# Kernel optimization log

Hardware: AMD Instinct MI355X
Metric: run time of the kernel (lower is better)

## Reference

```python
"""Hybrid decoder layer (Hymba-style parallel head groups) with macaron SwiGLU FFNs.

One layer computes, on the residual stream x (BATCH, SEQ, D_MODEL):
  x = x + 1/2 * SwiGLU_1(RMSNorm(x))                          macaron half-step FFN
  h = RMSNorm(x); u = h @ W_in (single combined projection, columns split by group)
  x = x + W_out [ GLA_group(u) ; MoBA_group(u) ]               parallel head groups
  x = x + CrossAttn(RMSNorm(x), RMSNorm(mem))                  4-head memory read
  x = x + 1/2 * SwiGLU_2(RMSNorm(x))                          macaron half-step FFN
Inputs: x (BATCH, SEQ, D_MODEL), mem (BATCH, 256, D_MODEL), per-layer weights with a
leading DEPTH axis. Output: (BATCH, SEQ, D_MODEL).
"""
import jax, jax.numpy as jnp
from jax import lax

D_MODEL = 2048
BATCH = 2
SEQ = 4096
DEPTH = 1

MEM_LEN = 256
EPS = 1e-6
NEG_INF = -1e30
D_FF = 5632
MIX_WIDTH = D_MODEL
GLA_WIDTH = MIX_WIDTH // 2
MOBA_WIDTH = MIX_WIDTH - GLA_WIDTH
GLA_HEADS = 4
GLA_DV = GLA_WIDTH // GLA_HEADS
GLA_DK = GLA_DV // 2
GLA_QK = GLA_HEADS * GLA_DK
GLA_GATE_RANK = 16
GLA_GATE_TAU = 16.0
GLA_CHUNK = 64
MOBA_DH = 128
MOBA_HEADS = MOBA_WIDTH // MOBA_DH
MOBA_BLOCK = 256
MOBA_TOPK = 3
MOBA_QCHUNK = 32
XATTN_HEADS = 4
XATTN_DH = 128
XATTN_WIDTH = XATTN_HEADS * XATTN_DH
IN_SPLITS = (GLA_QK, GLA_QK, GLA_WIDTH, GLA_WIDTH, GLA_GATE_RANK, MOBA_WIDTH, MOBA_WIDTH, MOBA_WIDTH)
W_IN_COLS = sum(IN_SPLITS)


def rms_norm(x, g):
    xf = x.astype(jnp.float32)
    y = xf * lax.rsqrt(jnp.mean(xf * xf, axis=-1, keepdims=True) + EPS)
    return (y * g.astype(jnp.float32)).astype(x.dtype)


def swiglu(h, w_gate, w_up, w_down):
    return (jax.nn.silu(h @ w_gate) * (h @ w_up)) @ w_down


def split_offsets(sizes):
    offs, acc = [], 0
    for s in sizes[:-1]:
        acc += s
        offs.append(acc)
    return offs


def gla_group(q, k, v, r, gate_lr, w_gate2, b_gate2, g_out):
    """Chunked gated linear attention. q,k: (B,T,H,dk); v,r: (B,T,H,dv); gate_lr: (B,T,R).
    S_t = diag(alpha_t) S_{t-1} + k_t v_t^T ; o_t = q_t S_t."""
    B, T, H, dk = q.shape
    dv = v.shape[-1]
    C = GLA_CHUNK
    N = T // C
    log_a = jax.nn.log_sigmoid((gate_lr @ w_gate2 + b_gate2).astype(jnp.float32)) / GLA_GATE_TAU
    log_a = log_a.reshape(B, T, H, dk)

    def chunks(a):
        return a.astype(jnp.float32).reshape(B, N, C, H, -1).transpose(0, 3, 1, 2, 4)

    qc = chunks(q) * (dk ** -0.5)
    kc, vc, ac = chunks(k), chunks(v), chunks(log_a)
    bcum = jnp.cumsum(ac, axis=3)
    b_last = bcum[:, :, :, -1:, :]
    q_dec = qc * jnp.exp(bcum)
    k_inv = kc * jnp.exp(-bcum)
    k_tail = kc * jnp.exp(b_last - bcum)
    causal = jnp.tril(jnp.ones((C, C), dtype=bool))
    att = jnp.where(causal, jnp.einsum('bhnid,bhnjd->bhnij', q_dec, k_inv), 0.0)
    o_intra = jnp.einsum('bhnij,bhnjv->bhniv', att, vc)
    upd = jnp.einsum('bhncd,bhncv->bhndv', k_tail, vc)
    decay = jnp.exp(b_last[:, :, :, 0, :])

    def step(S, inp):
        u, dcy = inp
        return dcy[..., None] * S + u, S

    S0 = jnp.zeros((B, H, dk, dv), jnp.float32)
    _, S_prev = lax.scan(step, S0, (jnp.moveaxis(upd, 2, 0), jnp.moveaxis(decay, 2, 0)))
    S_prev = jnp.moveaxis(S_prev, 0, 2)
    o_inter = jnp.einsum('bhncd,bhndv->bhncv', q_dec, S_prev)
    o = (o_intra + o_inter).transpose(0, 2, 3, 1, 4).reshape(B, T, H, dv)
    o = rms_norm(o, g_out) * jax.nn.silu(r.astype(jnp.float32))
    return o.reshape(B, T, H * dv).astype(q.dtype)


def moba_group(q, k, v, g_q, g_k):
    """Block-sparse causal attention with learned block choice (MoBA), QK-norm, NoPE.
    q,k,v: (B,T,H,dh) -> (B,T,H*dh)."""
    B, T, H, dh = q.shape
    BS, QC = MOBA_BLOCK, MOBA_QCHUNK
    NB = -(-T // BS)
    Tp = NB * BS
    n_sel = min(MOBA_TOPK, NB)
    scale = dh ** -0.5
    qh = rms_norm(q, g_q).transpose(0, 2, 1, 3)
    kh = rms_norm(k, g_k).transpose(0, 2, 1, 3)
    vh = v.transpose(0, 2, 1, 3)
    pad = ((0, 0), (0, 0), (0, Tp - T), (0, 0))
    kb = jnp.pad(kh, pad).reshape(B, H, NB, BS, dh)
    vb = jnp.pad(vh, pad).reshape(B, H, NB, BS, dh)
    k_mean = jnp.mean(kb, axis=3)
    qblk = jnp.arange(T) // BS
    gate = jnp.einsum('bhtd,bhnd->bhtn', qh, k_mean).astype(jnp.float32)
    past = jnp.arange(NB)[None, :] < qblk[:, None]
    gate = jnp.where(past, gate, NEG_INF)
    _, idx = lax.top_k(gate, n_sel)
    valid = idx < qblk[None, None, :, None]

    NQ = T // QC

    def qchunks(a):
        return jnp.moveaxis(a.reshape((B, H, NQ, QC) + a.shape[3:]), 2, 0)

    bi = jnp.arange(B)[:, None, None, None]
    hi = jnp.arange(H)[None, :, None, None]

    def one_chunk(args):
        q_c, idx_c, valid_c, c = args
        k_g = kb[bi, hi, idx_c]
        v_g = vb[bi, hi, idx_c]
        s_past = jnp.einsum('bhqd,bhqjkd->bhqjk', q_c, k_g).astype(jnp.float32) * scale
        s_past = jnp.where(valid_c[..., None], s_past, NEG_INF).reshape(B, H, QC, n_sel * BS)
        blk = (c * QC) // BS
        k_own = lax.dynamic_index_in_dim(kb, blk, axis=2, keepdims=False)
        v_own = lax.dynamic_index_in_dim(vb, blk, axis=2, keepdims=False)
        q_pos = c * QC + jnp.arange(QC)
        k_pos = blk * BS + jnp.arange(BS)
        s_own = jnp.einsum('bhqd,bhkd->bhqk', q_c, k_own).astype(jnp.float32) * scale
        s_own = jnp.where(k_pos[None, :] <= q_pos[:, None], s_own, NEG_INF)
        p = jax.nn.softmax(jnp.concatenate([s_past, s_own], axis=-1), axis=-1).astype(v_g.dtype)
        p_past = p[..., :n_sel * BS].reshape(B, H, QC, n_sel, BS)
        return (jnp.einsum('bhqjk,bhqjkd->bhqd', p_past, v_g)
                + jnp.einsum('bhqk,bhkd->bhqd', p[..., n_sel * BS:], v_own))

    out = lax.map(one_chunk, (qchunks(qh), qchunks(idx), qchunks(valid), jnp.arange(NQ)))
    out = jnp.moveaxis(out, 0, 2).reshape(B, H, T, dh)
    return out.transpose(0, 2, 1, 3).reshape(B, T, H * dh)


def memory_cross_attn(h, mem_n, w_q, w_kv, w_o, g_q, g_k):
    B, T, _ = h.shape
    M = mem_n.shape[1]
    q = rms_norm((h @ w_q).reshape(B, T, XATTN_HEADS, XATTN_DH), g_q)
    kv = (mem_n @ w_kv).reshape(B, M, 2, XATTN_HEADS, XATTN_DH)
    k = rms_norm(kv[:, :, 0], g_k)
    v = kv[:, :, 1]
    s = jnp.einsum('bthd,bmhd->bhtm', q, k).astype(jnp.float32) * (XATTN_DH ** -0.5)
    p = jax.nn.softmax(s, axis=-1).astype(v.dtype)
    o = jnp.einsum('bhtm,bmhd->bthd', p, v).reshape(B, T, XATTN_WIDTH)
    return o @ w_o


def setup_inputs(seed: int = 0) -> dict:
    key = jax.random.key(seed)
    ks = jax.random.split(key, 32)
    L = DEPTH

    def w(k, shape, fan_in):
        return jax.random.normal(k, shape, jnp.float32) * (fan_in ** -0.5)

    def gain(k, shape):
        return 1.0 + 0.05 * jax.random.normal(k, shape, jnp.float32)

    return {
        "x": jax.random.normal(ks[0], (BATCH, SEQ, D_MODEL), jnp.float32),
        "mem": jax.random.normal(ks[1], (BATCH, MEM_LEN, D_MODEL), jnp.float32),
        "ffn1_norm": gain(ks[2], (L, D_MODEL)),
        "ffn1_w_gate": w(ks[3], (L, D_MODEL, D_FF), D_MODEL),
        "ffn1_w_up": w(ks[4], (L, D_MODEL, D_FF), D_MODEL),
        "ffn1_w_down": w(ks[5], (L, D_FF, D_MODEL), D_FF),
        "mix_norm": gain(ks[6], (L, D_MODEL)),
        "w_in": w(ks[7], (L, D_MODEL, W_IN_COLS), D_MODEL),
        "gla_w_gate2": w(ks[8], (L, GLA_GATE_RANK, GLA_QK), GLA_GATE_RANK),
        "gla_b_gate2": 0.1 * jax.random.normal(ks[9], (L, GLA_QK), jnp.float32),
        "gla_out_norm": gain(ks[10], (L, GLA_DV)),
        "moba_q_norm": gain(ks[11], (L, MOBA_DH)),
        "moba_k_norm": gain(ks[12], (L, MOBA_DH)),
        "w_out": w(ks[13], (L, MIX_WIDTH, D_MODEL), MIX_WIDTH),
        "xattn_norm": gain(ks[14], (L, D_MODEL)),
        "mem_norm": gain(ks[15], (L, D_MODEL)),
        "xattn_w_q": w(ks[16], (L, D_MODEL, XATTN_WIDTH), D_MODEL),
        "xattn_w_kv": w(ks[17], (L, D_MODEL, 2 * XATTN_WIDTH), D_MODEL),
        "xattn_w_o": w(ks[18], (L, XATTN_WIDTH, D_MODEL), XATTN_WIDTH),
        "xattn_q_norm": gain(ks[19], (L, XATTN_DH)),
        "xattn_k_norm": gain(ks[20], (L, XATTN_DH)),
        "ffn2_norm": gain(ks[21], (L, D_MODEL)),
        "ffn2_w_gate": w(ks[22], (L, D_MODEL, D_FF), D_MODEL),
        "ffn2_w_up": w(ks[23], (L, D_MODEL, D_FF), D_MODEL),
        "ffn2_w_down": w(ks[24], (L, D_FF, D_MODEL), D_FF),
    }


def reference(x, mem, ffn1_norm, ffn1_w_gate, ffn1_w_up, ffn1_w_down, mix_norm, w_in,
              gla_w_gate2, gla_b_gate2, gla_out_norm, moba_q_norm, moba_k_norm, w_out,
              xattn_norm, mem_norm, xattn_w_q, xattn_w_kv, xattn_w_o, xattn_q_norm,
              xattn_k_norm, ffn2_norm, ffn2_w_gate, ffn2_w_up, ffn2_w_down):
    B, T, _ = x.shape
    offs = split_offsets(IN_SPLITS)
    for l in range(DEPTH):
        x = x + 0.5 * swiglu(rms_norm(x, ffn1_norm[l]), ffn1_w_gate[l], ffn1_w_up[l], ffn1_w_down[l])
        h = rms_norm(x, mix_norm[l])
        u = h @ w_in[l]
        g_q, g_k, g_v, g_r, g_lr, m_q, m_k, m_v = jnp.split(u, offs, axis=-1)
        o_gla = gla_group(g_q.reshape(B, T, GLA_HEADS, GLA_DK), g_k.reshape(B, T, GLA_HEADS, GLA_DK),
                          g_v.reshape(B, T, GLA_HEADS, GLA_DV), g_r.reshape(B, T, GLA_HEADS, GLA_DV),
                          g_lr, gla_w_gate2[l], gla_b_gate2[l], gla_out_norm[l])
        o_moba = moba_group(m_q.reshape(B, T, MOBA_HEADS, MOBA_DH), m_k.reshape(B, T, MOBA_HEADS, MOBA_DH),
                            m_v.reshape(B, T, MOBA_HEADS, MOBA_DH), moba_q_norm[l], moba_k_norm[l])
        x = x + jnp.concatenate([o_gla, o_moba], axis=-1) @ w_out[l]
        x = x + memory_cross_attn(rms_norm(x, xattn_norm[l]), rms_norm(mem, mem_norm[l]),
                                  xattn_w_q[l], xattn_w_kv[l], xattn_w_o[l],
                                  xattn_q_norm[l], xattn_k_norm[l])
        x = x + 0.5 * swiglu(rms_norm(x, ffn2_norm[l]), ffn2_w_gate[l], ffn2_w_up[l], ffn2_w_down[l])
    return x
```

## Files before the change

### kernel.hip

```cpp
#include <hip/hip_runtime.h>
#include <hip/hip_cooperative_groups.h>
#include <cstdio>
#include <cstdint>
namespace cg = cooperative_groups;
namespace pg8 {
#define PG8_LAS __attribute__((address_space(3)))
typedef unsigned short bf16_t;
typedef short bf16x8 __attribute__((ext_vector_type(8)));
typedef float f32x4 __attribute__((ext_vector_type(4)));
typedef unsigned u32x4 __attribute__((ext_vector_type(4)));
constexpr int BM = 256, BK = 64, HALF = 128, HTB = HALF * BK * 2  , STAGE_BYTES = 8 * HTB, NXCD = 8, WGM = 8;

__host__ __device__ __forceinline__ int lds_byte(int r, int c) { const int st = (r >> 4) * 2 + (c >> 5), rr = r & 15, cc = c & 31, ob = rr * 64 + cc * 2; return st * 1024 + (ob ^ (((ob >> 9) & 1) << 5)); }
__host__ __device__ __forceinline__ void stage_rc(int b, int& R, int& C) { const int st = b / 1024, sb = b % 1024, swz = sb ^ (((sb >> 9) & 1) << 5); R = (st >> 1) * 16 + swz / 64; C = (st & 1) * 32 + (swz % 64) / 2; }
__host__ __device__ __forceinline__ int perm32(int rho) { const int n = rho >> 4, i = rho & 15; return 8 * (i >> 2) + 4 * n + (i & 3); }

struct Unit { int pm, pn; };
struct Gemm { const bf16_t* A; const bf16_t* Bt; int M, N, K; };

struct StaticOrder {
    int nM, nN, nwg, G, c;
    __host__ __device__ void init(int M, int N, int G_, int c_) { nM = M / BM; nN = N / BM; nwg = nM * nN; G = G_; c = c_; }
    __host__ __device__ bool next(int i, Unit& u) const {
        const long L = (long)i * G + c; if (L >= nwg) return false;
        int wgid = (int)L; { const int q = nwg / NXCD, r = nwg % NXCD, xcd = wgid % NXCD, off = wgid / NXCD; wgid = (xcd < r ? xcd * (q + 1) : r * (q + 1) + (xcd - r) * q) + off; }
        const int nig = WGM * nN, gid = wgid / nig, fm = gid * WGM, gsz = (nM - fm) < WGM ? (nM - fm) : WGM;
        u.pm = fm + ((wgid % nig) % gsz); u.pn = (wgid % nig) / gsz; return true;
    }
    __device__ __forceinline__ void a_ready(const Unit&) const {}
    __device__ __forceinline__ void done(const Unit&) const {}
};


__device__ __forceinline__ unsigned cvt_pk_bf16(float lo, float hi) { unsigned r; asm volatile("v_cvt_pk_bf16_f32 %0, %1, %2" : "=v"(r) : "v"(lo), "v"(hi)); return r; }
typedef unsigned u32x2 __attribute__((ext_vector_type(2)));

__device__ __forceinline__ float row_rs(const float* SS, int row, int fq) {
    const f32x4* p = (const f32x4*)(SS + (size_t)row * 32 + fq * 8);
    const f32x4 a = p[0], b = p[1];
    float s = ((a[0] + a[1]) + (a[2] + a[3])) + ((b[0] + b[1]) + (b[2] + b[3]));
    s += __shfl_xor(s, 16); s += __shfl_xor(s, 32);
    return rsqrtf(s * (1.0f / 2048.0f) + 1e-6f);
}
__device__ __forceinline__ float silu_f(float g) { return g * __builtin_amdgcn_rcpf(1.0f + __expf(-g)); }

struct EpiSwiGLU {
    static constexpr bool PERM = true, AFTER_DRAIN = false;
    bf16_t* O; int ldc; const float* SS;
    __device__ __forceinline__ void operator()(const f32x4 (&acc)[2][2][4][2], const Unit& u, int wr, int wc, int fr, int fq) const {
        const int row0 = u.pm * BM + wr * 64 + fr, col0 = u.pn * HALF + wc * 32 + 8 * fq;
#pragma unroll
        for (int ai = 0; ai < 2; ++ai)
#pragma unroll
            for (int m = 0; m < 4; ++m) {
                const int row = row0 + ai * HALF + m * 16;
                const float rs = row_rs(SS, row, fq);
                float v[8];
#pragma unroll
                for (int n = 0; n < 2; ++n)
#pragma unroll
                    for (int j = 0; j < 4; ++j) { const float g = acc[ai][0][m][n][j] * rs, up = acc[ai][1][m][n][j] * rs; v[n * 4 + j] = silu_f(g) * up; }
                u32x4 w; w.x = cvt_pk_bf16(v[0], v[1]); w.y = cvt_pk_bf16(v[2], v[3]); w.z = cvt_pk_bf16(v[4], v[5]); w.w = cvt_pk_bf16(v[6], v[7]);
                *(u32x4*)(O + (size_t)row * ldc + col0) = w;
            }
    }
};

struct EpiResid {
    static constexpr bool PERM = false, AFTER_DRAIN = false;
    const float* base; float* out; int ldc; float alpha; bf16_t* XN; const float* gain; float* SS;
    __device__ __forceinline__ void operator()(const f32x4 (&acc)[2][2][4][2], const Unit& u, int wr, int wc, int fr, int fq) const {
        const int row0 = u.pm * BM + wr * 64 + fr, col0 = u.pn * BM + wc * 32 + 4 * fq;
#pragma unroll
        for (int ai = 0; ai < 2; ++ai)
#pragma unroll
            for (int m = 0; m < 4; ++m) {
                const int row = row0 + ai * HALF + m * 16; const size_t off = (size_t)row * ldc + col0; float ssq = 0.f;
#pragma unroll
                for (int bj = 0; bj < 2; ++bj)
#pragma unroll
                    for (int n = 0; n < 2; ++n) { const int c = bj * HALF + n * 16;
                        const f32x4 b = *(const f32x4*)(base + off + c); const f32x4 o = b + acc[ai][bj][m][n] * alpha;
                        *(f32x4*)(out + off + c) = o;
                        if (XN) { const f32x4 gv = *(const f32x4*)(gain + col0 + c); const f32x4 w = o * gv;
                            u32x2 pk; pk.x = cvt_pk_bf16(w[0], w[1]); pk.y = cvt_pk_bf16(w[2], w[3]); *(u32x2*)(XN + off + c) = pk;
                            ssq += (o[0] * o[0] + o[1] * o[1]) + (o[2] * o[2] + o[3] * o[3]); } }
                if (SS) { ssq += __shfl_xor(ssq, 16); ssq += __shfl_xor(ssq, 32); if (fq == 0) SS[(size_t)row * 32 + u.pn * 4 + wc] = ssq; }
                asm volatile("" ::: "memory");
            }
    }
};

template <bool LRX> struct EpiScale {
    static constexpr bool PERM = true, AFTER_DRAIN = false;
    bf16_t* O; int ldc; const float* SS; float* LR;
    __device__ __forceinline__ void operator()(const f32x4 (&acc)[2][2][4][2], const Unit& u, int wr, int wc, int fr, int fq) const {
        const int row0 = u.pm * BM + wr * 64 + fr, col0 = u.pn * BM + wc * 32 + 8 * fq;
#pragma unroll
        for (int ai = 0; ai < 2; ++ai)
#pragma unroll
            for (int m = 0; m < 4; ++m) {
                const int row = row0 + ai * HALF + m * 16;
                const float rs = SS ? row_rs(SS, row, fq) : 1.0f;
#pragma unroll
                for (int bj = 0; bj < 2; ++bj) { const f32x4 v0 = acc[ai][bj][m][0] * rs, v1 = acc[ai][bj][m][1] * rs;
                    u32x4 w; w.x = cvt_pk_bf16(v0[0], v0[1]); w.y = cvt_pk_bf16(v0[2], v0[3]); w.z = cvt_pk_bf16(v1[0], v1[1]); w.w = cvt_pk_bf16(v1[2], v1[3]);
                    *(u32x4*)(O + (size_t)row * ldc + col0 + bj * HALF) = w;
                    if (LRX) { if (u.pn == 12 && bj == 0 && wc == 0 && fq < 2) { *(f32x4*)(LR + (size_t)row * 16 + 8 * fq) = v0; *(f32x4*)(LR + (size_t)row * 16 + 8 * fq + 4) = v1; } } }
            }
    }
};
template <class Epi, class Sched, bool ALIGN_EPI = false, bool SP2 = false>
__device__ __forceinline__ void gemm_phase(PG8_LAS unsigned char* lds, const Gemm g, const Sched& S, const Epi& E) {
    const int tid = threadIdx.x, wid = __builtin_amdgcn_readfirstlane(tid >> 6), lane = tid & 63, wr = wid >> 2, wc = wid & 3, fr = lane & 15, fq = lane >> 4;
    const int K = g.K, nt = K / BK;
    unsigned voffA[2], voffB[2];
#pragma unroll
    for (int i = 0; i < 2; ++i) { int R, C; stage_rc(tid * 16 + i * 8192, R, C); const int Rb = Epi::PERM ? ((R & ~31) + perm32(R & 31)) : R;
        voffA[i] = (unsigned)(R * K + C) * 2u; voffB[i] = (unsigned)(Rb * K + C) * 2u; }
    const size_t kstep = (size_t)(BK * 2);
    const size_t hstep = (size_t)HALF * K * 2;
    const size_t tstep = 2 * hstep;
    const unsigned ldsw = (unsigned)wid * 1024u;
    const int aoff = lds_byte(wr * 64 + fr, fq * 8), boff = lds_byte(wc * 32 + fr, fq * 8);
#define PG8_SA(b, h) (((b) * 2 + (h)) * HTB)
#define PG8_SB(b, h) ((4 + (b) * 2 + (h)) * HTB)
#define PG8_STAGE(bufoff, gbase, voff) do { _Pragma("unroll") for (int _i = 0; _i < 2; ++_i) \
        __builtin_amdgcn_global_load_lds((const unsigned*)((const char*)(gbase) + (voff)[_i]), (PG8_LAS unsigned*)(lds + (bufoff) + ldsw + _i * 8192), 16, 0, 0); } while (0)
#define PG8_LDA(dst, b, h) do { _Pragma("unroll") for (int m = 0; m < 4; ++m) _Pragma("unroll") for (int k = 0; k < 2; ++k) dst[m][k] = *(const PG8_LAS bf16x8*)(lds + PG8_SA(b, h) + aoff + m * 2048 + k * 1024); } while (0)
#define PG8_LDB(dst, b, h) do { _Pragma("unroll") for (int n = 0; n < 2; ++n) _Pragma("unroll") for (int k = 0; k < 2; ++k) dst[n][k] = *(const PG8_LAS bf16x8*)(lds + PG8_SB(b, h) + boff + n * 2048 + k * 1024); } while (0)
#define PG8_MMA(ai, bj, At, Bt) do { __builtin_amdgcn_s_setprio(1); _Pragma("unroll") for (int m = 0; m < 4; ++m) _Pragma("unroll") for (int n = 0; n < 2; ++n) _Pragma("unroll") for (int k = 0; k < 2; ++k) \
        acc[ai][bj][m][n] = __builtin_amdgcn_mfma_f32_16x16x32_bf16(Bt[n][k], At[m][k], acc[ai][bj][m][n], 0, 0, 0); __builtin_amdgcn_s_setprio(0); } while (0)
#define PG8_WAIT_V(n) asm volatile("s_waitcnt vmcnt(" #n ")" ::: "memory")
#define PG8_WAIT_L(n) asm volatile("s_waitcnt lgkmcnt(" #n ")" ::: "memory")
#define PG8_BAR __builtin_amdgcn_s_barrier()
#define PG8_SCHED __builtin_amdgcn_sched_barrier(0)
    Unit cur, nxt; int ui = 0;
    if (!S.next(0, cur)) return;
    f32x4 acc[2][2][4][2];
#pragma unroll
    for (int a = 0; a < 2; ++a)
#pragma unroll
        for (int b = 0; b < 2; ++b)
#pragma unroll
            for (int m = 0; m < 4; ++m)
#pragma unroll
                for (int n = 0; n < 2; ++n) acc[a][b][m][n] = (f32x4){0.f, 0.f, 0.f, 0.f};
    bf16x8 At[4][2], B0[2][2], B1[2][2];
    const char* cA = (const char*)g.A + (size_t)cur.pm * tstep; const char* cB = (const char*)g.Bt + (size_t)cur.pn * tstep;
    S.a_ready(cur);
    if constexpr (SP2) {
        PG8_STAGE(PG8_SB(0, 0), cB, voffB); PG8_STAGE(PG8_SB(0, 1), cB + hstep, voffB); PG8_STAGE(PG8_SA(0, 0), cA, voffA); PG8_STAGE(PG8_SA(0, 1), cA + hstep, voffA);
        if (wr == 1) PG8_BAR;
        PG8_WAIT_V(2); PG8_BAR;
        PG8_STAGE(PG8_SB(1, 0), cB + kstep, voffB); PG8_STAGE(PG8_SA(1, 0), cA + kstep, voffA); PG8_STAGE(PG8_SB(1, 1), cB + hstep + kstep, voffB);
        PG8_WAIT_V(6); PG8_BAR;
    } else {
        PG8_STAGE(PG8_SB(0, 0), cB, voffB); PG8_STAGE(PG8_SA(0, 0), cA, voffA); PG8_STAGE(PG8_SB(0, 1), cB + hstep, voffB); PG8_STAGE(PG8_SA(0, 1), cA + hstep, voffA);
        if (wr == 1) PG8_BAR;
        PG8_WAIT_V(4); PG8_BAR;
        PG8_STAGE(PG8_SB(1, 0), cB + kstep, voffB); PG8_STAGE(PG8_SA(1, 0), cA + kstep, voffA); PG8_STAGE(PG8_SB(1, 1), cB + hstep + kstep, voffB);
        PG8_WAIT_V(6); PG8_BAR;
    }
    for (;;) {
        const bool has_next = S.next(ui + 1, nxt);
        const char* nA = has_next ? (const char*)g.A + (size_t)nxt.pm * tstep : cA; const char* nB = has_next ? (const char*)g.Bt + (size_t)nxt.pn * tstep : cB;
        for (int t = 0; t < nt; t += 2) {
            const bool last = (t == nt - 2);
            const char* a1 = cA + (size_t)(t + 1) * kstep;
            const char* a2 = last ? nA : cA + (size_t)(t + 2) * kstep; const char* b2 = last ? nB : cB + (size_t)(t + 2) * kstep;
            const char* a3 = a2 + kstep; const char* b3 = b2 + kstep;
            if (last && has_next) S.a_ready(nxt);
            if constexpr (SP2) {
            PG8_LDB(B0, 0, 0); PG8_LDB(B1, 0, 1); PG8_SCHED; PG8_LDA(At, 0, 0); PG8_STAGE(PG8_SA(1, 1), a1 + hstep, voffA);
            PG8_WAIT_V(8); PG8_WAIT_L(0); PG8_BAR; PG8_MMA(0, 0, At, B0); PG8_MMA(0, 1, At, B1); PG8_BAR; PG8_SCHED;
            PG8_LDA(At, 0, 1); PG8_STAGE(PG8_SB(0, 0), b2, voffB); PG8_STAGE(PG8_SB(0, 1), b2 + hstep, voffB); PG8_STAGE(PG8_SA(0, 0), a2, voffA);
            PG8_WAIT_V(8); PG8_WAIT_L(0); PG8_BAR; PG8_MMA(1, 0, At, B0); PG8_MMA(1, 1, At, B1); PG8_BAR; PG8_SCHED;
            PG8_LDB(B0, 1, 0); PG8_LDB(B1, 1, 1); PG8_SCHED; PG8_LDA(At, 1, 0); PG8_STAGE(PG8_SA(0, 1), a2 + hstep, voffA);
            PG8_WAIT_V(8); PG8_WAIT_L(0); PG8_BAR; PG8_MMA(0, 0, At, B0); PG8_MMA(0, 1, At, B1); PG8_BAR; PG8_SCHED;
            PG8_LDA(At, 1, 1); PG8_STAGE(PG8_SB(1, 0), b3, voffB); PG8_STAGE(PG8_SB(1, 1), b3 + hstep, voffB); PG8_STAGE(PG8_SA(1, 0), a3, voffA);
            PG8_WAIT_V(8); PG8_WAIT_L(0); PG8_BAR; PG8_MMA(1, 0, At, B0); PG8_MMA(1, 1, At, B1); PG8_BAR; PG8_SCHED;
            } else {
            PG8_LDB(B0, 0, 0); PG8_SCHED; PG8_LDA(At, 0, 0); PG8_STAGE(PG8_SA(1, 1), a1 + hstep, voffA);
            PG8_WAIT_L(8); PG8_BAR; PG8_WAIT_L(0); PG8_MMA(0, 0, At, B0); PG8_BAR; PG8_SCHED;
            PG8_LDB(B1, 0, 1); PG8_STAGE(PG8_SB(0, 0), b2, voffB);
            PG8_BAR; PG8_WAIT_L(0); PG8_MMA(0, 1, At, B1); PG8_BAR;
            PG8_LDA(At, 0, 1); PG8_STAGE(PG8_SA(0, 0), a2, voffA);
            PG8_BAR; PG8_WAIT_L(0); PG8_MMA(1, 0, At, B0); PG8_BAR; PG8_SCHED;
            PG8_STAGE(PG8_SB(0, 1), b2 + hstep, voffB);
            PG8_WAIT_V(6); PG8_BAR; PG8_MMA(1, 1, At, B1); PG8_BAR;
            PG8_LDB(B0, 1, 0); PG8_SCHED; PG8_LDA(At, 1, 0); PG8_STAGE(PG8_SA(0, 1), a2 + hstep, voffA);
            PG8_WAIT_L(8); PG8_BAR; PG8_WAIT_L(0); PG8_MMA(0, 0, At, B0); PG8_BAR; PG8_SCHED;
            PG8_LDB(B1, 1, 1); PG8_STAGE(PG8_SB(1, 0), b3, voffB);
            PG8_BAR; PG8_WAIT_L(0); PG8_MMA(0, 1, At, B1); PG8_BAR;
            PG8_LDA(At, 1, 1); PG8_STAGE(PG8_SA(1, 0), a3, voffA);
            PG8_BAR; PG8_WAIT_L(0); PG8_MMA(1, 0, At, B0); PG8_BAR; PG8_SCHED;
            PG8_STAGE(PG8_SB(1, 1), b3 + hstep, voffB);
            PG8_WAIT_V(6); PG8_BAR; PG8_MMA(1, 1, At, B1); PG8_BAR;
            }
        }
        if constexpr (ALIGN_EPI) { if (wr == 0) PG8_BAR; }
        if constexpr (!Epi::AFTER_DRAIN) { E(acc, cur, wr, wc, fr, fq); S.done(cur); }
        if (!has_next) break;
#pragma unroll
        for (int a = 0; a < 2; ++a)
#pragma unroll
            for (int b = 0; b < 2; ++b)
#pragma unroll
                for (int m = 0; m < 4; ++m)
#pragma unroll
                    for (int n = 0; n < 2; ++n) acc[a][b][m][n] = (f32x4){0.f, 0.f, 0.f, 0.f};
        cur = nxt; cA = nA; cB = nB; ++ui;
        if constexpr (ALIGN_EPI) { if (wr == 1) PG8_BAR; }
    }
    PG8_WAIT_V(0);
    if constexpr (!ALIGN_EPI) { if (wr == 0) PG8_BAR; }
    PG8_BAR;
    if constexpr (Epi::AFTER_DRAIN) { E.fused(acc, cur, wr, wc, fr, fq, lds, wid, lane); S.done(cur); }
#undef PG8_SA
#undef PG8_SB
#undef PG8_STAGE
#undef PG8_LDA
#undef PG8_LDB
#undef PG8_MMA
#undef PG8_WAIT_V
#undef PG8_WAIT_L
#undef PG8_BAR
#undef PG8_SCHED
}
}

constexpr int NWAVES = 8, NTHR = 512;
constexpr int B_ = 2, T_ = 4096, D_ = 2048, M_ = B_ * T_, FF_ = 5632, NGU = 2 * FF_, MEML = 256, MM_ = B_ * MEML;
constexpr int NIN = 6160, NINP = 6400;
constexpr int GQ_OFF = 0, GK_OFF = 512, GV_OFF = 1024, GR_OFF = 2048, MQ_OFF = 3072, MK_OFF = 4096, MV_OFF = 5120, NU = 6144;
constexpr float EPS = 1e-6f;
#ifndef MK_MULTI
#define MK_MULTI 0
#endif
#ifndef ANCHOR_GLA
#define ANCHOR_GLA 0
#endif
#ifndef ANCHOR_MOBA
#define ANCHOR_MOBA 0
#endif
#ifndef ANCHOR_XATTN
#define ANCHOR_XATTN 0
#endif
constexpr int NPH = 13;

constexpr size_t MiB = 1u << 20;
constexpr size_t WS_W1GU = 1 * MiB, WS_W1D = 45 * MiB, WS_W2GU = 67 * MiB, WS_W2D = 111 * MiB, WS_WIN = 133 * MiB, WS_WOUT = 158 * MiB,
                 WS_WQ = 166 * MiB, WS_WKV = 168 * MiB, WS_WO = 172 * MiB;
constexpr size_t WS_XN = 174 * MiB, WS_MEMN = 206 * MiB, WS_SS = 208 * MiB;
constexpr size_t WS_ACT = 209 * MiB;
constexpr size_t WS_XQ = WS_ACT, WS_XO = WS_ACT + 8 * MiB, WS_MKV = WS_ACT + 16 * MiB;
constexpr size_t WS_LR = 309 * MiB, WS_LA = 310 * MiB, WS_MIX = 326 * MiB, WS_KMEAN = 358 * MiB, WS_END = 359 * MiB;
constexpr int LDS_BYTES = 147456;

#define LAS __attribute__((address_space(3)))
typedef unsigned short bf16;
typedef unsigned v4u __attribute__((ext_vector_type(4)));
typedef unsigned v2u __attribute__((ext_vector_type(2)));
typedef float f32x4 __attribute__((ext_vector_type(4)));
typedef float f32x2 __attribute__((ext_vector_type(2)));
#define LDS_WAIT() asm volatile("s_waitcnt lgkmcnt(0)" ::: "memory")
__device__ __forceinline__ unsigned f2bf(float f) { unsigned u = __builtin_bit_cast(unsigned, f); return (u + 0x7fffu + ((u >> 16) & 1u)) >> 16; }
__device__ __forceinline__ unsigned pk2(float lo, float hi) { return f2bf(lo) | (f2bf(hi) << 16); }
__device__ __forceinline__ float bflo(unsigned u) { return __builtin_bit_cast(float, u << 16); }
__device__ __forceinline__ float bfhi(unsigned u) { return __builtin_bit_cast(float, u & 0xffff0000u); }
__device__ __forceinline__ float wave_sum(float v) {
#pragma unroll
    for (int o = 1; o < 64; o <<= 1) v += __shfl_xor(v, o);
    return v;
}


#ifndef ATT_NOMASK
#define ATT_NOMASK 0
#endif
#ifndef ATT_NOGATE
#define ATT_NOGATE 0
#endif
namespace att {
typedef unsigned short bf16;
using bf16x8 = __attribute__((ext_vector_type(8))) short;
using s16x4  = __attribute__((ext_vector_type(4))) short;
using f32x16 = __attribute__((ext_vector_type(16))) float;
using f32x4  = __attribute__((ext_vector_type(4))) float;
using u32x4  = __attribute__((ext_vector_type(4))) unsigned;
constexpr int   D = 128, NW = 8, QBLK = 32, KVBLK = 64;
constexpr float SCALE = 0.088388347648318440f;
constexpr float THR = 8.f;
constexpr size_t SHM_V = KVBLK * D * 2, SHM_K = KVBLK * D * 2, SHM_ATTN = 2 * SHM_V + 2 * SHM_K + NW * 64 * 4;
#define KSWZ(row, colB) ((row) * 256 + ((colB) ^ (((row) & 7) << 4)))
#define SBAR() __builtin_amdgcn_sched_barrier(0)
__device__ __forceinline__ int crow(int r, int hi) { return (r & 3) + 8 * (r >> 2) + 4 * hi; }
__device__ __forceinline__ unsigned cvtpk(float lo, float hi) { unsigned r; asm volatile("v_cvt_pk_bf16_f32 %0, %1, %2" : "=v"(r) : "v"(lo), "v"(hi)); return r; }
__device__ __forceinline__ float blo(unsigned u) { return __builtin_bit_cast(float, u << 16); }
__device__ __forceinline__ float bhi(unsigned u) { return __builtin_bit_cast(float, u & 0xffff0000u); }

__device__ __forceinline__ void partialSM(f32x16& p0, f32x16& p1, float& m_reg, float& mn, float& alpha) {
  constexpr float C = SCALE * 1.4426950408889634f;
  float pmax = p0[0]; for (int r = 1; r < 16; ++r) pmax = fmaxf(pmax, p0[r]); for (int r = 0; r < 16; ++r) pmax = fmaxf(pmax, p1[r]);
  { auto rr = __builtin_amdgcn_permlane32_swap(__float_as_uint(pmax), __float_as_uint(pmax), false, false);
    pmax = fmaxf(__uint_as_float(rr[0]), __uint_as_float(rr[1])); }
  if (__builtin_expect(__all(pmax - m_reg <= THR / SCALE), 1)) { mn = m_reg; alpha = 1.f; }
  else { mn = fmaxf(m_reg, pmax); alpha = __builtin_amdgcn_exp2f((m_reg - mn) * C); m_reg = mn; }
  float mnC = -mn * C;
  for (int r = 0; r < 16; ++r) p0[r] = fmaf(p0[r], C, mnC); for (int r = 0; r < 16; ++r) p1[r] = fmaf(p1[r], C, mnC);
  for (int r = 0; r < 16; ++r) p0[r] = __builtin_amdgcn_exp2f(p0[r]);
}
__device__ __forceinline__ void finishSM(f32x16& p0, f32x16& p1, float alpha, float& l_reg, bf16x8& pa0, bf16x8& pa1, bf16x8& pa2, bf16x8& pa3) {
  for (int r = 0; r < 16; ++r) p1[r] = __builtin_amdgcn_exp2f(p1[r]);
  float ps = 0; for (int r = 0; r < 16; ++r) ps += p0[r]; for (int r = 0; r < 16; ++r) ps += p1[r];
  { auto rr = __builtin_amdgcn_permlane32_swap(__float_as_uint(ps), __float_as_uint(ps), false, false);
    ps = __uint_as_float(rr[0]) + __uint_as_float(rr[1]); }
  l_reg = l_reg * alpha + ps;
#define PK4(P, BASE, OUT) do { unsigned a0 = cvtpk(P[BASE + 0], P[BASE + 1]), a1 = cvtpk(P[BASE + 2], P[BASE + 3]);   \
    unsigned b0 = cvtpk(P[BASE + 4], P[BASE + 5]), b1 = cvtpk(P[BASE + 6], P[BASE + 7]);                              \
    auto r0 = __builtin_amdgcn_permlane32_swap(a0, b0, false, false); auto r1 = __builtin_amdgcn_permlane32_swap(a1, b1, false, false); \
    u32x4 w = {r0[0], r1[0], r0[1], r1[1]}; OUT = *reinterpret_cast<bf16x8*>(&w); } while (0)
  PK4(p0, 0, pa0); PK4(p0, 8, pa1); PK4(p1, 0, pa2); PK4(p1, 8, pa3);
#undef PK4
}
__device__ __forceinline__ void qkt(f32x16& p0, f32x16& p1, const bf16* Ks, const bf16x8* qr, int r32, int hi) {
  p0 = f32x16{}; p1 = f32x16{};
  for (int d0 = 0; d0 < 8; ++d0) { int cb = (d0 * 16 + hi * 8) * 2;
    bf16x8 b0 = *reinterpret_cast<const bf16x8*>((const char*)Ks + KSWZ(r32, cb));
    bf16x8 b1 = *reinterpret_cast<const bf16x8*>((const char*)Ks + KSWZ(32 + r32, cb));
    p0 = __builtin_amdgcn_mfma_f32_32x32x16_bf16(b0, qr[d0], p0, 0, 0, 0);
    p1 = __builtin_amdgcn_mfma_f32_32x32x16_bf16(b1, qr[d0], p1, 0, 0, 0); }
}
__device__ __forceinline__ void qkt_l(f32x16& p0, f32x16& p1, const bf16* Ks, const char* Qs, int qrow, int r32, int hi) {
  p0 = f32x16{}; p1 = f32x16{};
  int qopq = 0; asm volatile("" : "+v"(qopq));
  for (int d0 = 0; d0 < 8; ++d0) { int cb = (d0 * 16 + hi * 8) * 2;
    bf16x8 b0 = *reinterpret_cast<const bf16x8*>((const char*)Ks + KSWZ(r32, cb));
    bf16x8 b1 = *reinterpret_cast<const bf16x8*>((const char*)Ks + KSWZ(32 + r32, cb));
    bf16x8 q = *reinterpret_cast<const bf16x8*>(Qs + qopq + KSWZ(qrow, cb));
    p0 = __builtin_amdgcn_mfma_f32_32x32x16_bf16(b0, q, p0, 0, 0, 0);
    p1 = __builtin_amdgcn_mfma_f32_32x32x16_bf16(b1, q, p1, 0, 0, 0); }
}
__device__ __forceinline__ int v_st(int k, int c) { const int kk = (k & ~0xC) | ((k & 4) << 1) | ((k & 8) >> 1); return ((kk >> 3) * 4 + (c >> 5)) * 512 + ((kk & 7) * 32 + (c & 31)) * 2; }
__device__ __forceinline__ int v_rd_base(int lane) { return ((lane & 3) << 3) | (((lane >> 2) & 3) << 6) | (((lane >> 4) & 1) << 5) | (((lane >> 5) & 1) << 8); }
constexpr int v_rd_off(int d0, int ks, int half) { return d0 * 512 + ks * 4096 + half * 2048; }
template <int OFF> __device__ __forceinline__ s16x4 tr_read(int vb) {
  s16x4 r; asm volatile("ds_read_b64_tr_b16 %0, %1 offset:%2" : "=&v"(r) : "v"(vb), "i"(OFF) : "memory"); return r;
}
template <int D0> __device__ __forceinline__ void pv_one(f32x16& od, int vb, bf16x8 pa0, bf16x8 pa1, bf16x8 pa2, bf16x8 pa3) {
  const s16x4 l0 = tr_read<v_rd_off(D0, 0, 0)>(vb), h0 = tr_read<v_rd_off(D0, 0, 1)>(vb), l1 = tr_read<v_rd_off(D0, 1, 0)>(vb), h1 = tr_read<v_rd_off(D0, 1, 1)>(vb);
  const s16x4 l2 = tr_read<v_rd_off(D0, 2, 0)>(vb), h2 = tr_read<v_rd_off(D0, 2, 1)>(vb), l3 = tr_read<v_rd_off(D0, 3, 0)>(vb), h3 = tr_read<v_rd_off(D0, 3, 1)>(vb);
  asm volatile("s_waitcnt lgkmcnt(0)" ::: "memory"); SBAR();
#define PK(L, H) (bf16x8){L[0], L[1], L[2], L[3], H[0], H[1], H[2], H[3]}
  od = __builtin_amdgcn_mfma_f32_32x32x16_bf16(pa0, PK(l0, h0), od, 0, 0, 0);
  od = __builtin_amdgcn_mfma_f32_32x32x16_bf16(pa1, PK(l1, h1), od, 0, 0, 0);
  od = __builtin_amdgcn_mfma_f32_32x32x16_bf16(pa2, PK(l2, h2), od, 0, 0, 0);
  od = __builtin_amdgcn_mfma_f32_32x32x16_bf16(pa3, PK(l3, h3), od, 0, 0, 0);
#undef PK
}
__device__ __forceinline__ void pv_d0(f32x16* o, int vb, bf16x8 pa0, bf16x8 pa1, bf16x8 pa2, bf16x8 pa3) {
  pv_one<0>(o[0], vb, pa0, pa1, pa2, pa3); pv_one<1>(o[1], vb, pa0, pa1, pa2, pa3); pv_one<2>(o[2], vb, pa0, pa1, pa2, pa3); pv_one<3>(o[3], vb, pa0, pa1, pa2, pa3);
}
__device__ __forceinline__ bf16x8 knorm8(bf16x8 v, const float* g) {
  const u32x4 w = *reinterpret_cast<const u32x4*>(&v);
  float f[8] = {blo(w.x), bhi(w.x), blo(w.y), bhi(w.y), blo(w.z), bhi(w.z), blo(w.w), bhi(w.w)};
  float ss = 0.f;
#pragma unroll
  for (int i = 0; i < 8; ++i) ss += f[i] * f[i];
  ss += __shfl_xor(ss, 1); ss += __shfl_xor(ss, 2); ss += __shfl_xor(ss, 4); ss += __shfl_xor(ss, 8);
  const float rs = rsqrtf(ss * (1.0f / 128.0f) + 1e-6f);
  u32x4 o = {cvtpk(f[0] * rs * g[0], f[1] * rs * g[1]), cvtpk(f[2] * rs * g[2], f[3] * rs * g[3]), cvtpk(f[4] * rs * g[4], f[5] * rs * g[5]), cvtpk(f[6] * rs * g[6], f[7] * rs * g[7])};
  return *reinterpret_cast<bf16x8*>(&o);
}

template <int LDQ, int LDK, int LDO, int MODE, int SD, int VOFFB, bool PIPE, bool QL>
__device__ __forceinline__ void attn_body(const bf16* __restrict__ Qb, const bf16* __restrict__ Kh, bf16* __restrict__ Ob, int seq, char* lds,
                                          const float* __restrict__ gq, const float* __restrict__ gk, const float* __restrict__ kmean, int qblk) {
  const int tid = threadIdx.x, wid = tid >> 6, lane = tid & 63, r32 = lane & 31, hi = lane >> 5;
  bf16* V_lds = (bf16*)lds; bf16* K_lds = (bf16*)(lds + 2 * SHM_V);
  float* ws = (float*)(lds + 2 * SHM_V + 2 * SHM_K) + wid * 64; float* li_l = ws; float* al_l = ws + 32;
  float m_reg = -1e30f, l_reg = 0; f32x16 o[4] = {}; bf16x8 qr[8];
  const bf16* Qw = Qb + (long)(wid * QBLK + r32) * LDQ + hi * 8;
#pragma unroll
  for (int d0 = 0; d0 < 8; ++d0) qr[d0] = *reinterpret_cast<const bf16x8*>(Qw + d0 * 16);
  unsigned sel = 0;
  if constexpr (MODE == 0) {
    float ss = 0.f;
#pragma unroll
    for (int d0 = 0; d0 < 8; ++d0) { const u32x4 w = *reinterpret_cast<const u32x4*>(&qr[d0]);
      const float f[8] = {blo(w.x), bhi(w.x), blo(w.y), bhi(w.y), blo(w.z), bhi(w.z), blo(w.w), bhi(w.w)};
#pragma unroll
      for (int i = 0; i < 8; ++i) ss += f[i] * f[i]; }
    ss += __shfl_xor(ss, 32);
    const float rs = rsqrtf(ss * (1.0f / 128.0f) + 1e-6f);
#pragma unroll
    for (int d0 = 0; d0 < 8; ++d0) { const u32x4 w = *reinterpret_cast<const u32x4*>(&qr[d0]);
      const f32x4 g0 = *reinterpret_cast<const f32x4*>(gq + d0 * 16 + hi * 8), g1 = *reinterpret_cast<const f32x4*>(gq + d0 * 16 + hi * 8 + 4);
      u32x4 ow = {cvtpk(blo(w.x) * rs * g0[0], bhi(w.x) * rs * g0[1]), cvtpk(blo(w.y) * rs * g0[2], bhi(w.y) * rs * g0[3]), cvtpk(blo(w.z) * rs * g1[0], bhi(w.z) * rs * g1[1]), cvtpk(blo(w.w) * rs * g1[2], bhi(w.w) * rs * g1[3])};
      qr[d0] = *reinterpret_cast<bf16x8*>(&ow); }
  }
  if constexpr (MODE == 1 && !ATT_NOGATE) {
    float* km_l = (float*)(lds + SHM_ATTN + 512 + 65536);
    *reinterpret_cast<f32x4*>(km_l + tid * 4) = *reinterpret_cast<const f32x4*>(kmean + tid * 4); __syncthreads();
    float b1 = -3e38f, b2 = -3e38f, b3 = -3e38f; int i1 = -1, i2 = -1, i3 = -1;
#pragma unroll 1
    for (int n = 0; n < qblk; ++n) { float acc = 0.f;
#pragma unroll
      for (int d0 = 0; d0 < 8; ++d0) { const u32x4 w = *reinterpret_cast<const u32x4*>(&qr[d0]); const float* kp = km_l + n * 128 + d0 * 16 + hi * 8;
        const f32x4 k0 = *reinterpret_cast<const f32x4*>(kp), k1 = *reinterpret_cast<const f32x4*>(kp + 4);
        acc += blo(w.x) * k0[0] + bhi(w.x) * k0[1] + blo(w.y) * k0[2] + bhi(w.y) * k0[3] + blo(w.z) * k1[0] + bhi(w.z) * k1[1] + blo(w.w) * k1[2] + bhi(w.w) * k1[3]; }
      acc += __shfl_xor(acc, 32);
      if (acc > b1) { b3 = b2; i3 = i2; b2 = b1; i2 = i1; b1 = acc; i1 = n; } else if (acc > b2) { b3 = b2; i3 = i2; b2 = acc; i2 = n; } else if (acc > b3) { b3 = acc; i3 = n; } }
    sel = (i1 >= 0 ? 1u << i1 : 0u) | (i2 >= 0 ? 1u << i2 : 0u) | (i3 >= 0 ? 1u << i3 : 0u);
    asm volatile("" : "+v"(sel));
  }
  const char* Q_lds = lds + SHM_ATTN + 512; const int qrow = wid * QBLK + r32;
  if constexpr (QL) {
#pragma unroll
    for (int d0 = 0; d0 < 8; ++d0) *reinterpret_cast<bf16x8*>((char*)Q_lds + KSWZ(qrow, (d0 * 16 + hi * 8) * 2)) = qr[d0];
  }
#define QKT(P0, P1, KS) do { if constexpr (QL) qkt_l(P0, P1, KS, Q_lds, qrow, r32, hi); else qkt(P0, P1, KS, qr, r32, hi); } while (0)
  const int sr = tid >> 4, sc = (tid & 15) * 8, vst0 = v_st(sr, sc), vst1 = v_st(32 + sr, sc);
  const float* gk_l = (const float*)(lds + SHM_ATTN);
  if constexpr (MODE == 0) { if (tid < 128) ((float*)(lds + SHM_ATTN))[tid] = gk[tid]; __syncthreads(); }
  const int vb0 = (int)(uintptr_t)V_lds + v_rd_base(lane);
  struct { bf16x8 vs0, vs1, ks0, ks1; } sr_[2];
  const unsigned toff = (unsigned)(sr * LDK + sc) * 2u;
#define SLOAD(i, k0) do { const char* kb_ = (const char*)Kh + (size_t)(k0) * (size_t)(LDK * 2); \
    sr_[i].vs0 = *reinterpret_cast<const bf16x8*>(kb_ + VOFFB + toff); sr_[i].vs1 = *reinterpret_cast<const bf16x8*>(kb_ + (VOFFB + 32 * LDK * 2) + toff); \
    sr_[i].ks0 = *reinterpret_cast<const bf16x8*>(kb_ + toff); sr_[i].ks1 = *reinterpret_cast<const bf16x8*>(kb_ + (32 * LDK * 2) + toff); } while (0)
#define KN(x) ((MODE == 0) ? knorm8((x), gk_l + sc) : (x))
#define SWRITE(b, i) do { *(bf16x8*)((char*)V_lds + (b) * SHM_V + vst0) = sr_[i].vs0;          \
    *(bf16x8*)((char*)V_lds + (b) * SHM_V + vst1) = sr_[i].vs1; int kc = sc * 2;               \
    *(bf16x8*)((char*)K_lds + (b) * SHM_K + KSWZ(sr, kc)) = KN(sr_[i].ks0);                       \
    *(bf16x8*)((char*)K_lds + (b) * SHM_K + KSWZ(32 + sr, kc)) = KN(sr_[i].ks1); } while (0)
#define SWAIT() do { if constexpr (SD == 2) asm volatile("s_waitcnt vmcnt(4)" ::: "memory"); else asm volatile("s_waitcnt vmcnt(0)" ::: "memory"); } while (0)
#define RESC(a) do { if (__any((a) < 1.f)) { if (hi == 0) al_l[r32] = (a); asm volatile("s_waitcnt lgkmcnt(0)" ::: "memory"); \
    for (int d = 0; d < 4; ++d) for (int r = 0; r < 16; ++r) o[d][r] *= al_l[crow(r, hi)]; } } while (0)
#define MASK(P0, P1, tile) do { if constexpr (MODE == 1 && !ATT_NOMASK) { const int nb_ = (tile) >> 2; const float ninf_ = -__builtin_inff(); \
    if (nb_ < qblk) { if (!((sel >> nb_) & 1u)) { for (int r = 0; r < 16; ++r) { P0[r] = ninf_; P1[r] = ninf_; } } } \
    else { const int thr_ = rowthr - ((tile) & 3) * 64;     \
      for (int r = 0; r < 16; ++r) { const int c_ = (r & 3) + 8 * (r >> 2); if (c_ > thr_) P0[r] = ninf_; if (c_ + 32 > thr_) P1[r] = ninf_; } } } } while (0)
  const int rowthr = wid * 32 + r32 - 4 * hi;
  const int NT = seq / KVBLK;
  if constexpr (PIPE) {
  f32x16 pA0, pA1, pB0, pB1; float mnA, mnB, alA, alB; bf16x8 pa0, pa1, pa2, pa3;
  constexpr int SE = 0, SO = SD - 1;
  SLOAD(SE, 0); asm volatile("s_waitcnt vmcnt(0)" ::: "memory"); SWRITE(0, SE); __syncthreads();
  QKT(pA0, pA1, K_lds); MASK(pA0, pA1, 0); partialSM(pA0, pA1, m_reg, mnA, alA);
  SLOAD(SO, KVBLK); if constexpr (SD == 2) { if (2 < NT) SLOAD(SE, 2 * KVBLK); }
  SWAIT(); SWRITE(1, SO); __syncthreads();
  for (int j = 1; j + 1 < NT; j += 2) {
    SBAR(); QKT(pB0, pB1, (bf16*)((char*)K_lds + SHM_K)); MASK(pB0, pB1, j);
    finishSM(pA0, pA1, alA, l_reg, pa0, pa1, pa2, pa3); SBAR();
    SLOAD(SO, (j + SD) * KVBLK); SBAR();
    pv_d0(o, vb0, pa0, pa1, pa2, pa3); partialSM(pB0, pB1, m_reg, mnB, alB);
    __syncthreads(); SWAIT(); SWRITE(0, SE);
    RESC(alB); __syncthreads();
    SBAR(); QKT(pA0, pA1, K_lds); MASK(pA0, pA1, j + 1);
    finishSM(pB0, pB1, alB, l_reg, pa0, pa1, pa2, pa3); SBAR();
    if (SD == 1 || j + 3 < NT) SLOAD(SE, (j + 1 + SD) * KVBLK); SBAR();
    pv_d0(o, vb0 + (int)SHM_V, pa0, pa1, pa2, pa3); partialSM(pA0, pA1, m_reg, mnA, alA);
    __syncthreads(); SWAIT(); SWRITE(1, SO);
    RESC(alA); __syncthreads();
  }
  SBAR(); QKT(pB0, pB1, (bf16*)((char*)K_lds + SHM_K)); MASK(pB0, pB1, NT - 1);
  finishSM(pA0, pA1, alA, l_reg, pa0, pa1, pa2, pa3); SBAR();
  pv_d0(o, vb0, pa0, pa1, pa2, pa3); partialSM(pB0, pB1, m_reg, mnB, alB);
  __syncthreads(); RESC(alB);
  finishSM(pB0, pB1, alB, l_reg, pa0, pa1, pa2, pa3); SBAR();
  pv_d0(o, vb0 + (int)SHM_V, pa0, pa1, pa2, pa3);
  } else {
    f32x16 p0, p1; float mn, al; bf16x8 pa0, pa1, pa2, pa3;
#define TILE(buf, t) do { SBAR(); QKT(p0, p1, (bf16*)((char*)K_lds + (buf) * SHM_K)); MASK(p0, p1, (t)); \
      partialSM(p0, p1, m_reg, mn, al); finishSM(p0, p1, al, l_reg, pa0, pa1, pa2, pa3); RESC(al); SBAR(); \
      pv_d0(o, vb0 + (buf) * (int)SHM_V, pa0, pa1, pa2, pa3); } while (0)
    SLOAD(0, 0); asm volatile("s_waitcnt vmcnt(0)" ::: "memory"); SWRITE(0, 0); __syncthreads();
    SLOAD(1, KVBLK);
#pragma unroll 1
    for (int t = 0; t < NT; t += 2) {
      if (t + 2 < NT) SLOAD(0, (t + 2) * KVBLK);
      TILE(0, t);
      SWRITE(1, 1); __syncthreads();
      if (t + 3 < NT) SLOAD(1, (t + 3) * KVBLK);
      TILE(1, t + 1);
      if (t + 2 < NT) SWRITE(0, 0);
      __syncthreads();
    }
#undef TILE
  }
  if (hi == 0) li_l[r32] = l_reg; asm volatile("s_waitcnt lgkmcnt(0)" ::: "memory");
  float rli[16];
#pragma unroll
  for (int r = 0; r < 16; ++r) rli[r] = __builtin_amdgcn_rcpf(li_l[crow(r, hi)]);
  bf16* Ow = Ob + (long)(wid * QBLK) * LDO;
#pragma unroll
  for (int r = 0; r < 16; ++r) { int orow = crow(r, hi);
    for (int d0 = 0; d0 < 4; ++d0) Ow[(long)orow * LDO + d0 * 32 + r32] = (bf16)(cvtpk(o[d0][r] * rli[r], 0.f) & 0xffffu); }
  __syncthreads();
#undef SLOAD
#undef KN
#undef SWRITE
#undef SWAIT
#undef RESC
#undef MASK
#undef QKT
}
#undef KSWZ
#undef SBAR
}
struct Args { const float* in[25]; float* out; unsigned char* ws; int lo1, hi1, lo2, hi2; };

__device__ __forceinline__ void transpose_item(const float* W, int K, int N, bf16* WT, int dst_row0, LAS float* scr, int k0, int n0, int lane) {
    const int nn = n0 + (lane & 31); const bool ok = nn < N;
#pragma unroll 8
    for (int i = 0; i < 32; ++i) { const int kk = 2 * i + (lane >> 5); scr[kk * 33 + (lane & 31)] = ok ? W[(size_t)(k0 + kk) * N + nn] : 0.f; }
    LDS_WAIT(); asm volatile("" ::: "memory");
    const int c = lane & 7;
#pragma unroll
    for (int j = 0; j < 4; ++j) { const int n = (lane >> 3) + 8 * j; const LAS float* s = scr + (8 * c) * 33 + n;
        v4u o; o.x = pk2(s[0 * 33], s[1 * 33]); o.y = pk2(s[2 * 33], s[3 * 33]); o.z = pk2(s[4 * 33], s[5 * 33]); o.w = pk2(s[6 * 33], s[7 * 33]);
        *(v4u*)(WT + (size_t)(dst_row0 + n) * K + k0 + 8 * c) = o; }
    LDS_WAIT(); asm volatile("" ::: "memory");
}

#define XB_TMO      128
#define XB_XCNT(j)  (256  + 64 * (j))
#define XB_XSUB(j)  (1280 + 64 * (j))
#define XB_XGEN(j)  (2304 + 64 * (j))
#define XB_TOP      3328
#define XB_TOPGEN   3392
#define XCD_BAR_WORDS 3456
#define XB_SPIN_CAP (1u << 18)

__device__ __forceinline__ unsigned xb_ld(unsigned* p)              { return __hip_atomic_load(p, __ATOMIC_RELAXED, __HIP_MEMORY_SCOPE_AGENT); }
__device__ __forceinline__ unsigned xb_add(unsigned* p, unsigned v) { return __hip_atomic_fetch_add(p, v, __ATOMIC_RELAXED, __HIP_MEMORY_SCOPE_AGENT); }
__device__ __forceinline__ unsigned xb_xcc_id() { return (unsigned)__builtin_amdgcn_s_getreg((3 << 11) | 20) & 0xFu; }
#define XB_SPIN(cond, bar) do { unsigned _sp = 0; while (cond) { __builtin_amdgcn_s_sleep(1); \
    if ((++_sp & 255u) == 0u) { if (xb_ld(&(bar)[XB_TMO])) break; if (_sp > XB_SPIN_CAP) { atomicAdd(&(bar)[XB_TMO], 1u); break; } } } } while (0)

struct XcdBarrier {
    unsigned* bar; unsigned x;
    volatile LAS unsigned* st;
};

__device__ __forceinline__ XcdBarrier xcd_barrier_post(unsigned* bar, volatile LAS unsigned* st) {
    XcdBarrier b; b.bar = bar; b.x = xb_xcc_id(); b.st = st;
    if (threadIdx.x == 0) (void)xb_add(&bar[XB_XCNT(b.x)], 1u);
    return b;
}
__device__ __forceinline__ void xcd_barrier_complete(unsigned* bar, unsigned x, unsigned& nloc, unsigned& nx) {
    const unsigned G = gridDim.x * gridDim.y * gridDim.z;
    unsigned sum, cnt, mine, sp = 0u;
    for (;;) {
        sum = 0u; cnt = 0u; mine = 0u;
#pragma unroll
        for (unsigned j = 0; j < 16; ++j) { const unsigned c = xb_ld(&bar[XB_XCNT(j)]); sum += c; cnt += (c > 0u) ? 1u : 0u; mine = (j == x) ? c : mine; }
        if (sum == G) break;
        __builtin_amdgcn_s_sleep(1);
        if ((++sp & 255u) == 0u) { if (xb_ld(&bar[XB_TMO])) break; if (sp > XB_SPIN_CAP) { atomicAdd(&bar[XB_TMO], 1u); break; } }
    }
    nloc = mine > 0u ? mine : 1u; nx = cnt > 0u ? cnt : 1u;
}

__device__ __forceinline__ void xcd_barrier(const XcdBarrier& b) {
    asm volatile("s_waitcnt vmcnt(0)" ::: "memory");
    __syncthreads();
    if (threadIdx.x == 0) {
        unsigned* bar = b.bar;
        __builtin_amdgcn_s_waitcnt(0);
        unsigned nloc = b.st[0], nx = b.st[1];
        if (nloc == 0u) { xcd_barrier_complete(bar, b.x, nloc, nx); b.st[0] = nloc; b.st[1] = nx; }
        const unsigned old = xb_add(&bar[XB_XSUB(b.x)], 1u);
        const unsigned gen = old / nloc;
        if (old + 1u == (gen + 1u) * nloc) {
            __builtin_amdgcn_fence(__ATOMIC_RELEASE, "agent");
            asm volatile("s_waitcnt vmcnt(0)" ::: "memory");
            const unsigned og = xb_add(&bar[XB_TOP], 1u);
            const unsigned tg = og / nx;
            if (og + 1u == (tg + 1u) * nx) xb_add(&bar[XB_TOPGEN], 1u);
            else XB_SPIN(xb_ld(&bar[XB_TOPGEN]) == tg, bar);
            __builtin_amdgcn_fence(__ATOMIC_ACQUIRE, "agent");
            xb_add(&bar[XB_XGEN(b.x)], 1u);
            asm volatile("s_waitcnt vmcnt(0)" ::: "memory");
        } else {
            XB_SPIN(xb_ld(&bar[XB_XGEN(b.x)]) == gen, bar);
            __builtin_amdgcn_fence(__ATOMIC_ACQUIRE, "agent");
            asm volatile("s_waitcnt vmcnt(0)" ::: "memory");
        }
    }
    __syncthreads();
}
struct Item { const float* W; bf16* WT; int K, N, k0, n0, drow; };
constexpr int IT_GU = (D_ / 64) * (FF_ / 128), IT_DN = (FF_ / 64) * (D_ / 128), IT_IN = (D_ / 64) * (NINP / 128), IT_OUT = (D_ / 64) * (D_ / 128), IT_Q = (D_ / 64) * (512 / 128), IT_KV = (D_ / 64) * (1024 / 128), IT_O = (512 / 64) * (D_ / 128);
constexpr int IL_W1GU = 0, IL_W1D = 2 * IT_GU, IL_WIN = IL_W1D + IT_DN, IL_WOUT = IL_WIN + IT_IN, IL_WQ = IL_WOUT + IT_OUT, IL_WKV = IL_WQ + IT_Q, IL_WO = IL_WKV + IT_KV, IL_W2GU = IL_WO + IT_O, IL_W2D = IL_W2GU + 2 * IT_GU, IL_END = IL_W2D + IT_DN;
__device__ __forceinline__ void decode_item(int r, const Args& a, unsigned char* ws, Item& it) {
    const float* W; bf16* WT; int K, N, NP, mode = 0;
    if (r < IL_W1D) { const bool up = r >= IT_GU; r -= up ? IT_GU : 0; W = a.in[up ? 4 : 3]; WT = (bf16*)(ws + WS_W1GU); K = D_; N = FF_; NP = FF_; mode = up ? 2 : 1; }
    else if (r < IL_WIN) { r -= IL_W1D; W = a.in[5]; WT = (bf16*)(ws + WS_W1D); K = FF_; N = D_; NP = D_; }
    else if (r < IL_WOUT) { r -= IL_WIN; W = a.in[7]; WT = (bf16*)(ws + WS_WIN); K = D_; N = NIN; NP = NINP; }
    else if (r < IL_WQ) { r -= IL_WOUT; W = a.in[13]; WT = (bf16*)(ws + WS_WOUT); K = D_; N = D_; NP = D_; }
    else if (r < IL_WKV) { r -= IL_WQ; W = a.in[16]; WT = (bf16*)(ws + WS_WQ); K = D_; N = 512; NP = 512; }
    else if (r < IL_WO) { r -= IL_WKV; W = a.in[17]; WT = (bf16*)(ws + WS_WKV); K = D_; N = 1024; NP = 1024; }
    else if (r < IL_W2GU) { r -= IL_WO; W = a.in[18]; WT = (bf16*)(ws + WS_WO); K = 512; N = D_; NP = D_; }
    else if (r < IL_W2D) { r -= IL_W2GU; const bool up = r >= IT_GU; r -= up ? IT_GU : 0; W = a.in[up ? 23 : 22]; WT = (bf16*)(ws + WS_W2GU); K = D_; N = FF_; NP = FF_; mode = up ? 2 : 1; }
    else { r -= IL_W2D; W = a.in[24]; WT = (bf16*)(ws + WS_W2D); K = FF_; N = D_; NP = D_; }
    const int nblk = NP / 128, kb = r / nblk, nb = r - kb * nblk, n0 = nb * 128;
    it.W = W; it.WT = WT; it.K = K; it.N = N; it.k0 = kb * 64; it.n0 = n0;
    it.drow = mode ? nb * 256 + (mode == 2 ? 128 : 0) : n0;
}
__device__ __forceinline__ void item_convert(const Item& it, int lane) {
    const int nn = it.n0 + 2 * lane; const bool ok = nn < it.N;
    const f32x2* p = (const f32x2*)(it.W + (size_t)it.k0 * it.N + (ok ? nn : 0)); const size_t st = (size_t)(it.N >> 1);
    f32x2 v[64];
#pragma unroll
    for (int i = 0; i < 64; ++i) v[i] = p[i * st];
    if (!ok) {
#pragma unroll
        for (int i = 0; i < 64; ++i) v[i] = (f32x2){0.f, 0.f}; }
    int dr = it.drow + 2 * lane;
    if (it.N == NIN) dr = nn < 3072 ? nn : (nn < 3088 ? 6144 + (nn - 3072) : (nn < NIN ? nn - 16 : nn));
    bf16* o0 = it.WT + (size_t)dr * it.K + it.k0; bf16* o1 = o0 + it.K;
#pragma unroll
    for (int j = 0; j < 8; ++j) {
        v4u x0, x1;
        x0.x = pg8::cvt_pk_bf16(v[8 * j][0], v[8 * j + 1][0]); x0.y = pg8::cvt_pk_bf16(v[8 * j + 2][0], v[8 * j + 3][0]); x0.z = pg8::cvt_pk_bf16(v[8 * j + 4][0], v[8 * j + 5][0]); x0.w = pg8::cvt_pk_bf16(v[8 * j + 6][0], v[8 * j + 7][0]);
        x1.x = pg8::cvt_pk_bf16(v[8 * j][1], v[8 * j + 1][1]); x1.y = pg8::cvt_pk_bf16(v[8 * j + 2][1], v[8 * j + 3][1]); x1.z = pg8::cvt_pk_bf16(v[8 * j + 4][1], v[8 * j + 5][1]); x1.w = pg8::cvt_pk_bf16(v[8 * j + 6][1], v[8 * j + 7][1]);
        *(v4u*)(o0 + 8 * j) = x0; *(v4u*)(o1 + 8 * j) = x1; }
}
__device__ __forceinline__ void convert_range(int lo, int hi, int first, int stride, const Args& a, unsigned char* ws, LAS float* scr, int lane) {
#pragma unroll 1
    for (int r = lo + first; r < hi; r += stride) { Item it; decode_item(r, a, ws, it); item_convert(it, lane); }
}

template <bool KNORM>
__device__ __forceinline__ void attn_block(const bf16* K, const bf16* V, int ld, int limit, float q0, float q1, float& m, float& l, float& o0, float& o1, LAS float* sc, int lane) {
    float bm = -1e30f;
    limit = __builtin_amdgcn_readfirstlane(limit);
    for (int key = 0; key < limit; ++key) {
        const unsigned kk = *(const unsigned*)(K + (size_t)key * ld + 2 * lane);
        const float k0 = bflo(kk), k1 = bfhi(kk);
        float s = wave_sum(q0 * k0 + q1 * k1);
        if (KNORM) { const float ss = wave_sum(k0 * k0 + k1 * k1); s *= rsqrtf(ss * (1.0f / 128.0f) + EPS); }
        if (lane == 0) sc[key] = s;
        bm = fmaxf(bm, s);
    }
    const float mn = fmaxf(m, bm), corr = __expf(m - mn);
    l *= corr; o0 *= corr; o1 *= corr;
    LDS_WAIT();
    for (int key = 0; key < limit; ++key) {
        const float p = __expf(sc[key] - mn); l += p;
        const unsigned vv = *(const unsigned*)(V + (size_t)key * ld + 2 * lane);
        o0 += p * bflo(vv); o1 += p * bfhi(vv);
    }
    LDS_WAIT();
    m = mn;
}

typedef short bf16x8_t __attribute__((ext_vector_type(8)));
constexpr int KTS = 72, QS = 136;
constexpr size_t WS_UPDT = WS_W1GU, WS_SPT = WS_XN, WS_DEC = WS_KMEAN + 512 * 1024;
__device__ __forceinline__ float logsig(float x) { return fminf(x, 0.f) - log1pf(__expf(-fabsf(x))); }
__device__ __forceinline__ void load_vt(const bf16* U, size_t row0, int vcol, LAS bf16* VTw, int lane) {
    const v4u* p = (const v4u*)(U + (row0 + lane) * NINP + vcol);
#pragma unroll
    for (int c = 0; c < 4; ++c) { const v4u x = p[c]; const unsigned w[4] = {x.x, x.y, x.z, x.w};
#pragma unroll
        for (int e = 0; e < 4; ++e) { VTw[(c * 8 + 2 * e) * KTS + lane] = (bf16)(w[e] & 0xffffu); VTw[(c * 8 + 2 * e + 1) * KTS + lane] = (bf16)(w[e] >> 16); } }
}
__device__ __forceinline__ void gla_a(int task, const bf16* U, const float* LR, const float* w2, const float* b2, float* BCUM, float* DEC, float* UPDT, LAS unsigned char* lds, int tid) {
    const int lane = tid & 63, wave = tid >> 6, l15 = lane & 15, lq = lane >> 4;
    const int bh = task >> 6, n = task & 63, b = bh >> 2, h = bh & 3; const size_t row0 = (size_t)b * T_ + n * 64;
    LAS bf16* KT = (LAS bf16*)lds;
    LAS float* segtot = (LAS float*)(lds + 18432);
    LAS bf16* VTw = (LAS bf16*)(lds + 20480 + wave * 4608);
    const int d = tid & 127, ig = tid >> 7;
    float w2c[16];
#pragma unroll
    for (int j = 0; j < 16; ++j) w2c[j] = w2[j * 512 + h * 128 + d];
    const float bias = b2[h * 128 + d];
    float c[16]; float run = 0.f;
#pragma unroll
    for (int ii = 0; ii < 16; ++ii) { const f32x4* lr = (const f32x4*)(LR + (row0 + ig * 16 + ii) * 16); float acc = bias;
#pragma unroll
        for (int j4 = 0; j4 < 4; ++j4) { const f32x4 v = lr[j4]; acc += v[0] * w2c[4 * j4] + v[1] * w2c[4 * j4 + 1] + v[2] * w2c[4 * j4 + 2] + v[3] * w2c[4 * j4 + 3]; }
        run += logsig(acc) * (1.0f / 16.0f); c[ii] = run; }
    segtot[ig * 128 + d] = run;
    load_vt(U, row0, GV_OFF + h * 256 + 32 * wave, VTw, lane);
    __syncthreads();
    const float s0 = segtot[d], s1 = segtot[128 + d], s2 = segtot[256 + d], s3 = segtot[384 + d];
    const float pre = ((ig > 0 ? s0 : 0.f) + (ig > 1 ? s1 : 0.f)) + (ig > 2 ? s2 : 0.f), blast = ((s0 + s1) + s2) + s3;
    unsigned short kraw[16];
#pragma unroll
    for (int ii = 0; ii < 16; ++ii) kraw[ii] = U[(row0 + ig * 16 + ii) * NINP + GK_OFF + h * 128 + d];
    asm volatile("" ::: "memory");
    unsigned pk[8];
#pragma unroll
    for (int ii = 0; ii < 16; ii += 2) { float kt[2];
#pragma unroll
        for (int e = 0; e < 2; ++e) { const size_t row = row0 + ig * 16 + ii + e; const float bc = pre + c[ii + e];
            BCUM[row * 512 + h * 128 + d] = bc;
            kt[e] = bflo((unsigned)kraw[ii + e]) * __expf(blast - bc); }
        pk[ii >> 1] = pk2(kt[0], kt[1]); }
    *(LAS v4u*)(KT + d * KTS + ig * 16) = (v4u){pk[0], pk[1], pk[2], pk[3]};
    *(LAS v4u*)(KT + d * KTS + ig * 16 + 8) = (v4u){pk[4], pk[5], pk[6], pk[7]};
    if (ig == 0) DEC[(size_t)task * 128 + d] = __expf(blast);
    __syncthreads();
    f32x4 acc[8][2];
#pragma unroll
    for (int dt = 0; dt < 8; ++dt) { acc[dt][0] = (f32x4){0.f, 0.f, 0.f, 0.f}; acc[dt][1] = (f32x4){0.f, 0.f, 0.f, 0.f}; }
#pragma unroll
    for (int ks = 0; ks < 2; ++ks) {
        const bf16x8_t B0 = *(const LAS bf16x8_t*)(VTw + (l15) * KTS + ks * 32 + 8 * lq), B1 = *(const LAS bf16x8_t*)(VTw + (16 + l15) * KTS + ks * 32 + 8 * lq);
#pragma unroll
        for (int dt = 0; dt < 8; ++dt) { const bf16x8_t A = *(const LAS bf16x8_t*)(KT + (dt * 16 + l15) * KTS + ks * 32 + 8 * lq);
            acc[dt][0] = __builtin_amdgcn_mfma_f32_16x16x32_bf16(A, B0, acc[dt][0], 0, 0, 0); acc[dt][1] = __builtin_amdgcn_mfma_f32_16x16x32_bf16(A, B1, acc[dt][1], 0, 0, 0); } }
    float* up = UPDT + (size_t)task * 32768;
#pragma unroll
    for (int dt = 0; dt < 8; ++dt)
#pragma unroll
        for (int nt = 0; nt < 2; ++nt) *(f32x4*)(up + (32 * wave + nt * 16 + l15) * 128 + dt * 16 + lq * 4) = acc[dt][nt];
    __syncthreads();
}
__device__ __forceinline__ void gla_scan(int idx, const float* __restrict__ UPDT, const float* __restrict__ DEC, bf16* __restrict__ SPT) {
    const int d4 = idx & 31, v = (idx >> 5) & 255, bh = idx >> 13;
    f32x4 S = (f32x4){0.f, 0.f, 0.f, 0.f};
    const size_t e0 = (size_t)v * 128 + d4 * 4;
#pragma unroll 1
    for (int n0 = 0; n0 < 64; n0 += 16) {
        f32x4 u[16], dc[16];
#pragma unroll
        for (int j = 0; j < 16; ++j) { const size_t task = (size_t)bh * 64 + n0 + j; u[j] = *(const f32x4*)(UPDT + task * 32768 + e0); dc[j] = *(const f32x4*)(DEC + task * 128 + d4 * 4); }
        asm volatile("" ::: "memory");
#pragma unroll
        for (int j = 0; j < 16; ++j) { const size_t task = (size_t)bh * 64 + n0 + j;
            v2u pk; pk.x = pg8::cvt_pk_bf16(S[0], S[1]); pk.y = pg8::cvt_pk_bf16(S[2], S[3]); *(v2u*)(SPT + task * 32768 + e0) = pk;
            S = dc[j] * S + u[j]; }
    }
}
__device__ __forceinline__ void gla_c(int task, const bf16* U, const float* BCUM, const bf16* SPT, const float* gout, bf16* MIX, LAS unsigned char* lds, int tid) {
    const int lane = tid & 63, wave = tid >> 6, l15 = lane & 15, lq = lane >> 4;
    const int bh = task >> 6, n = task & 63, b = bh >> 2, h = bh & 3; const size_t row0 = (size_t)b * T_ + n * 64;
    LAS bf16* QD = (LAS bf16*)lds;
    LAS bf16* KI = (LAS bf16*)(lds + 17408);
    LAS bf16* ATT = (LAS bf16*)(lds + 34816);
    LAS float* SSQ = (LAS float*)(lds + 44032);
    LAS bf16* VTw = (LAS bf16*)(lds + 46080 + wave * 4608);
    const int d = tid & 127, ig = tid >> 7;
    { v4u q8[2], k8[2]; f32x4 bc0[2], bc1[2];
#pragma unroll
      for (int rep = 0; rep < 2; ++rep) { const int idx = tid + NTHR * rep, i = idx >> 4, c8 = (idx & 15) * 8; const size_t row = row0 + i;
          q8[rep] = *(const v4u*)(U + row * NINP + GQ_OFF + h * 128 + c8); k8[rep] = *(const v4u*)(U + row * NINP + GK_OFF + h * 128 + c8);
          bc0[rep] = *(const f32x4*)(BCUM + row * 512 + h * 128 + c8); bc1[rep] = *(const f32x4*)(BCUM + row * 512 + h * 128 + c8 + 4); }
#pragma unroll
      for (int rep = 0; rep < 2; ++rep) { const int idx = tid + NTHR * rep, i = idx >> 4, c8 = (idx & 15) * 8;
          const float bc[8] = {bc0[rep][0], bc0[rep][1], bc0[rep][2], bc0[rep][3], bc1[rep][0], bc1[rep][1], bc1[rep][2], bc1[rep][3]};
          const unsigned qw[4] = {q8[rep].x, q8[rep].y, q8[rep].z, q8[rep].w}, kw[4] = {k8[rep].x, k8[rep].y, k8[rep].z, k8[rep].w};
          unsigned qo[4], ko[4];
#pragma unroll
          for (int e = 0; e < 4; ++e) { const float e0 = __expf(bc[2 * e]), e1 = __expf(bc[2 * e + 1]);
              qo[e] = pg8::cvt_pk_bf16(bflo(qw[e]) * 0.08838834764831845f * e0, bfhi(qw[e]) * 0.08838834764831845f * e1);
              ko[e] = pg8::cvt_pk_bf16(bflo(kw[e]) * __builtin_amdgcn_rcpf(e0), bfhi(kw[e]) * __builtin_amdgcn_rcpf(e1)); }
          *(LAS v4u*)(QD + i * QS + c8) = (v4u){qo[0], qo[1], qo[2], qo[3]}; *(LAS v4u*)(KI + i * QS + c8) = (v4u){ko[0], ko[1], ko[2], ko[3]}; } }
    load_vt(U, row0, GV_OFF + h * 256 + 32 * wave, VTw, lane);
    bf16x8_t sp[2][4];
#pragma unroll
    for (int vt = 0; vt < 2; ++vt)
#pragma unroll
        for (int ks = 0; ks < 4; ++ks) sp[vt][ks] = *(const bf16x8_t*)(SPT + (size_t)task * 32768 + (32 * wave + vt * 16 + l15) * 128 + ks * 32 + 8 * lq);
    v2u rr8[4][2];
#pragma unroll
    for (int it = 0; it < 4; ++it)
#pragma unroll
        for (int vt = 0; vt < 2; ++vt) rr8[it][vt] = *(const v2u*)(U + (row0 + it * 16 + l15) * NINP + GR_OFF + h * 256 + 32 * wave + vt * 16 + lq * 4);
    __syncthreads();
#pragma unroll
    for (int tt = 0; tt < 2; ++tt) { const int tile = 2 * wave + tt, it = tile >> 2, jt = tile & 3;
        f32x4 sv = (f32x4){0.f, 0.f, 0.f, 0.f};
        if (jt <= it) {
#pragma unroll
            for (int ks = 0; ks < 4; ++ks) { const bf16x8_t A = *(const LAS bf16x8_t*)(KI + (jt * 16 + l15) * QS + ks * 32 + 8 * lq), B = *(const LAS bf16x8_t*)(QD + (it * 16 + l15) * QS + ks * 32 + 8 * lq);
                sv = __builtin_amdgcn_mfma_f32_16x16x32_bf16(A, B, sv, 0, 0, 0); } }
        const int i = it * 16 + l15, j0 = jt * 16 + lq * 4;
#pragma unroll
        for (int r = 0; r < 4; ++r) if (j0 + r > i) sv[r] = 0.f;
        v2u pk; pk.x = pk2(sv[0], sv[1]); pk.y = pk2(sv[2], sv[3]);
        *(LAS v2u*)(ATT + i * KTS + j0) = pk; }
    __syncthreads();
    f32x4 acc[2][4];
#pragma unroll
    for (int it = 0; it < 4; ++it) { acc[0][it] = (f32x4){0.f, 0.f, 0.f, 0.f}; acc[1][it] = (f32x4){0.f, 0.f, 0.f, 0.f};
#pragma unroll
        for (int ks = 0; ks < 4; ++ks) { const bf16x8_t B = *(const LAS bf16x8_t*)(QD + (it * 16 + l15) * QS + ks * 32 + 8 * lq);
            acc[0][it] = __builtin_amdgcn_mfma_f32_16x16x32_bf16(sp[0][ks], B, acc[0][it], 0, 0, 0); acc[1][it] = __builtin_amdgcn_mfma_f32_16x16x32_bf16(sp[1][ks], B, acc[1][it], 0, 0, 0); }
#pragma unroll
        for (int ks = 0; ks < 2; ++ks) { const bf16x8_t B = *(const LAS bf16x8_t*)(ATT + (it * 16 + l15) * KTS + ks * 32 + 8 * lq);
            const bf16x8_t A0 = *(const LAS bf16x8_t*)(VTw + (l15) * KTS + ks * 32 + 8 * lq), A1 = *(const LAS bf16x8_t*)(VTw + (16 + l15) * KTS + ks * 32 + 8 * lq);
            acc[0][it] = __builtin_amdgcn_mfma_f32_16x16x32_bf16(A0, B, acc[0][it], 0, 0, 0); acc[1][it] = __builtin_amdgcn_mfma_f32_16x16x32_bf16(A1, B, acc[1][it], 0, 0, 0); } }
#pragma unroll
    for (int it = 0; it < 4; ++it) { float ssq = 0.f;
#pragma unroll
        for (int vt = 0; vt < 2; ++vt) { const f32x4 x = acc[vt][it]; ssq += (x[0] * x[0] + x[1] * x[1]) + (x[2] * x[2] + x[3] * x[3]); }
        ssq += __shfl_xor(ssq, 16); ssq += __shfl_xor(ssq, 32);
        if (lq == 0) SSQ[wave * 64 + it * 16 + l15] = ssq; }
    __syncthreads();
#pragma unroll
    for (int it = 0; it < 4; ++it) { const int i = it * 16 + l15; float tot = 0.f;
#pragma unroll
        for (int w = 0; w < 8; ++w) tot += SSQ[w * 64 + i];
        const float rinv = rsqrtf(tot * (1.0f / 256.0f) + EPS); const size_t row = row0 + i;
#pragma unroll
        for (int vt = 0; vt < 2; ++vt) { const int v = 32 * wave + vt * 16 + lq * 4;
            const v2u rr = rr8[it][vt]; const f32x4 g = *(const f32x4*)(gout + v); const f32x4 x = acc[vt][it];
            v2u pk; pk.x = pk2(x[0] * rinv * g[0] * pg8::silu_f(bflo(rr.x)), x[1] * rinv * g[1] * pg8::silu_f(bfhi(rr.x)));
            pk.y = pk2(x[2] * rinv * g[2] * pg8::silu_f(bflo(rr.y)), x[3] * rinv * g[3] * pg8::silu_f(bfhi(rr.y)));
            *(v2u*)(MIX + row * D_ + h * 256 + v) = pk; } }
    __syncthreads();
}

__global__ void __launch_bounds__(NTHR, 2) hymba_fwd(Args a) {
    extern __shared__ __attribute__((aligned(16))) unsigned char lds_raw[];
    LAS unsigned char* lds = (LAS unsigned char*)lds_raw;
    cg::grid_group grid = cg::this_grid();
    const int tid = threadIdx.x, lane = tid & 63, wave = __builtin_amdgcn_readfirstlane(tid >> 6);
    const int G = gridDim.x, gw = blockIdx.x * NWAVES + wave, NGW = G * NWAVES;
    unsigned char* ws = a.ws;
    volatile LAS unsigned* xst = (volatile LAS unsigned*)(lds + LDS_BYTES - 64);
    if (tid < 16) xst[tid] = 0u;
    __syncthreads();
    const XcdBarrier bar = xcd_barrier_post((unsigned*)ws, xst);
    const float* x = a.in[0]; float* out = a.out;
    bf16 *W1GU = (bf16*)(ws + WS_W1GU), *W1D = (bf16*)(ws + WS_W1D), *W2GU = (bf16*)(ws + WS_W2GU), *W2D = (bf16*)(ws + WS_W2D), *WIN = (bf16*)(ws + WS_WIN),
         *WOUT = (bf16*)(ws + WS_WOUT), *WQ = (bf16*)(ws + WS_WQ), *WKV = (bf16*)(ws + WS_WKV), *WO = (bf16*)(ws + WS_WO);
    bf16 *XN = (bf16*)(ws + WS_XN), *MEMN = (bf16*)(ws + WS_MEMN), *ACT = (bf16*)(ws + WS_ACT), *U = (bf16*)(ws + WS_ACT), *XQ = (bf16*)(ws + WS_XQ), *XO = (bf16*)(ws + WS_XO),
         *MKV = (bf16*)(ws + WS_MKV), *MIX = (bf16*)(ws + WS_MIX);
    float *SS = (float*)(ws + WS_SS), *ORAW = (float*)(ws + WS_XN), *LR = (float*)(ws + WS_LR), *LA = (float*)(ws + WS_LA), *KMEAN = (float*)(ws + WS_KMEAN);
    float *UPDT = (float*)(ws + WS_UPDT), *DEC = (float*)(ws + WS_DEC); bf16* SPT = (bf16*)(ws + WS_SPT);
#define IN(k) (a.lo1 <= (k) && (k) < a.hi1)
#define SEAM(k) do { if (a.lo1 <= (k) && (k) < a.hi1 && ((k) + 1 < a.hi1 || a.lo2 < a.hi2)) { if (a.hi2 < 0) grid.sync(); else xcd_barrier(bar); } } while (0)

    if (IN(0)) {
        LAS float* scr = (LAS float*)(lds + wave * 16384);
        convert_range(IL_W1GU, IL_W1D, gw, NGW, a, ws, scr, lane);
        if (gw >= 768) convert_range(IL_WOUT, IL_W2GU, gw - 768, NGW - 768, a, ws, scr, lane);
        const float* g1 = a.in[2];
        for (int m = gw; m < M_; m += NGW) {
            const f32x4* xr = (const f32x4*)(x + (size_t)m * D_) + lane; f32x4 v[8]; float ss = 0.f;
#pragma unroll
            for (int j = 0; j < 8; ++j) { v[j] = xr[64 * j]; ss += (v[j][0] * v[j][0] + v[j][1] * v[j][1]) + (v[j][2] * v[j][2] + v[j][3] * v[j][3]); }
            ss = wave_sum(ss);
#pragma unroll
            for (int j = 0; j < 8; ++j) { const f32x4 gv = ((const f32x4*)g1)[lane + 64 * j]; const f32x4 w = v[j] * gv; v2u pk; pk.x = pk2(w[0], w[1]); pk.y = pk2(w[2], w[3]);
                *(v2u*)(XN + (size_t)m * D_ + 4 * lane + 256 * j) = pk; }
            if (lane < 32) SS[(size_t)m * 32 + lane] = (lane == 0) ? ss : 0.f;
        }
        const float* gm = a.in[15]; const float* mem = a.in[1];
        for (int m = gw; m < MM_; m += NGW) {
            const f32x4* xr = (const f32x4*)(mem + (size_t)m * D_) + lane; f32x4 v[8]; float ss = 0.f;
#pragma unroll
            for (int j = 0; j < 8; ++j) { v[j] = xr[64 * j]; ss += (v[j][0] * v[j][0] + v[j][1] * v[j][1]) + (v[j][2] * v[j][2] + v[j][3] * v[j][3]); }
            const float rs = rsqrtf(wave_sum(ss) * (1.0f / D_) + EPS);
#pragma unroll
            for (int j = 0; j < 8; ++j) { const f32x4 gv = ((const f32x4*)gm)[lane + 64 * j]; const f32x4 w = v[j] * gv * rs; v2u pk; pk.x = pk2(w[0], w[1]); pk.y = pk2(w[2], w[3]);
                *(v2u*)(MEMN + (size_t)m * D_ + 4 * lane + 256 * j) = pk; }
        }
        __syncthreads();
    }
    SEAM(0);
#ifdef PROBE_SYNCS
    for (int i_ = 0; i_ < PROBE_SYNCS; ++i_) xcd_barrier(bar);
#endif
    if (IN(1)) {
        pg8::Gemm g{XN, W1GU, M_, NGU, D_}; pg8::StaticOrder S; S.init(M_, NGU, G, (int)blockIdx.x);
        pg8::EpiSwiGLU E{ACT, FF_, SS};
        pg8::gemm_phase<pg8::EpiSwiGLU, pg8::StaticOrder, true, true>(lds, g, S, E);
        if ((int)blockIdx.x >= 128) convert_range(IL_W1D, IL_WOUT, ((int)blockIdx.x - 128) * NWAVES + wave, (G - 128) * NWAVES, a, ws, (LAS float*)(lds + wave * 16384), lane);
    }
    SEAM(1);
    if (IN(2)) {
        pg8::Gemm g{ACT, W1D, M_, D_, FF_}; pg8::StaticOrder S; S.init(M_, D_, G, (int)blockIdx.x);
        pg8::EpiResid E{x, out, D_, 0.5f, XN, a.in[6], SS};
        pg8::gemm_phase<pg8::EpiResid, pg8::StaticOrder, true, true>(lds, g, S, E);
    }
    SEAM(2);
    if (IN(3)) {
        pg8::Gemm g{XN, WIN, M_, NU, D_}; pg8::StaticOrder S; S.init(M_, NU, G, (int)blockIdx.x);
        pg8::EpiScale<false> E{U, NINP, SS, nullptr};
        pg8::gemm_phase<pg8::EpiScale<false>, pg8::StaticOrder, true, true>(lds, g, S, E);
        {
            const bf16* WLR = WIN + (size_t)NU * D_; const int l15 = lane & 15, lq = lane >> 4;
            LAS float* lrp = (LAS float*)lds;
            LAS float* rsl = (LAS float*)(lds + 16384);
            for (int rb = blockIdx.x; rb < M_ / 32; rb += G) { const size_t row0 = (size_t)rb * 32;
                f32x4 la[2] = {(f32x4){0.f, 0.f, 0.f, 0.f}, (f32x4){0.f, 0.f, 0.f, 0.f}};
#pragma unroll
                for (int half = 0; half < 2; ++half) { bf16x8_t Bf[4], Af[4][2];
#pragma unroll
                    for (int kk = 0; kk < 4; ++kk) { const int ko = (wave * 8 + half * 4 + kk) * 32 + 8 * lq;
                        Bf[kk] = *(const bf16x8_t*)(WLR + (size_t)l15 * D_ + ko);
#pragma unroll
                        for (int mt = 0; mt < 2; ++mt) Af[kk][mt] = *(const bf16x8_t*)(XN + (row0 + mt * 16 + l15) * D_ + ko); }
                    asm volatile("" ::: "memory");
#pragma unroll
                    for (int kk = 0; kk < 4; ++kk)
#pragma unroll
                        for (int mt = 0; mt < 2; ++mt) la[mt] = __builtin_amdgcn_mfma_f32_16x16x32_bf16(Af[kk][mt], Bf[kk], la[mt], 0, 0, 0); }
#pragma unroll
                for (int mt = 0; mt < 2; ++mt)
#pragma unroll
                    for (int r = 0; r < 4; ++r) lrp[wave * 512 + (mt * 16 + lq * 4 + r) * 16 + l15] = la[mt][r];
                if (tid < 32) { const f32x4* sp = (const f32x4*)(SS + (row0 + tid) * 32); float t = 0.f;
#pragma unroll
                    for (int j = 0; j < 8; ++j) { const f32x4 v = sp[j]; t += (v[0] + v[1]) + (v[2] + v[3]); }
                    rsl[tid] = rsqrtf(t * (1.0f / D_) + EPS); }
                __syncthreads();
                { float t = 0.f;
#pragma unroll
                  for (int w = 0; w < 8; ++w) t += lrp[w * 512 + tid];
                  LR[row0 * 16 + tid] = t * rsl[tid >> 4]; }
                __syncthreads(); }
        }
    }
    SEAM(3);
    if (IN(4)) {
        const float* w2 = a.in[8]; const float* b2 = a.in[9];
        if (!ANCHOR_GLA) { for (int task = blockIdx.x; task < 512; task += G) gla_a(task, U, LR, w2, b2, LA, DEC, UPDT, lds, tid); }
        if (ANCHOR_GLA) for (int idx = blockIdx.x * NTHR + tid; idx < M_ * 512; idx += G * NTHR) {
            const int row = idx >> 9, c = idx & 511; const float* lr = LR + (size_t)row * 16; float acc = b2[c];
#pragma unroll
            for (int j = 0; j < 16; ++j) acc += lr[j] * w2[j * 512 + c];
            const float ls = fminf(acc, 0.f) - log1pf(__expf(-fabsf(acc)));
            LA[idx] = ls * (1.0f / 16.0f);
        }
        const float* gq = a.in[11]; const float* gk = a.in[12];
        const int e8 = (lane & 15) * 8, sub = lane >> 4;
        f32x4 gq0 = *(const f32x4*)(gq + e8), gq1 = *(const f32x4*)(gq + e8 + 4), gk0 = *(const f32x4*)(gk + e8), gk1 = *(const f32x4*)(gk + e8 + 4);
        v4u qv[4][2];
#pragma unroll
        for (int rr = 0; rr < 4; ++rr)
#pragma unroll
            for (int j = 0; j < 2; ++j) qv[rr][j] = *(const v4u*)(U + (size_t)(gw + rr * NGW) * NINP + MQ_OFF + (sub + 4 * j) * 128 + e8);
        asm volatile("" ::: "memory");
#pragma unroll
        for (int rr = 0; rr < 4; ++rr) { const int row = gw + rr * NGW;
#pragma unroll
            for (int j = 0; j < 2; ++j) { const int hh = sub + 4 * j; bf16* p = U + (size_t)row * NINP + MQ_OFF + hh * 128 + e8;
                const v4u r = qv[rr][j]; float f[8] = {bflo(r.x), bfhi(r.x), bflo(r.y), bfhi(r.y), bflo(r.z), bfhi(r.z), bflo(r.w), bfhi(r.w)};
                float ss = 0.f;
#pragma unroll
                for (int i = 0; i < 8; ++i) ss += f[i] * f[i];
                ss += __shfl_xor(ss, 1); ss += __shfl_xor(ss, 2); ss += __shfl_xor(ss, 4); ss += __shfl_xor(ss, 8);
                const float rs = rsqrtf(ss * (1.0f / 128.0f) + EPS);
                v4u o; o.x = pk2(f[0] * rs * gq0[0], f[1] * rs * gq0[1]); o.y = pk2(f[2] * rs * gq0[2], f[3] * rs * gq0[3]); o.z = pk2(f[4] * rs * gq1[0], f[5] * rs * gq1[1]); o.w = pk2(f[6] * rs * gq1[2], f[7] * rs * gq1[3]);
                *(v4u*)p = o; }
        }
        for (int task = blockIdx.x; task < B_ * 8 * 16; task += G) {
            const int b = task >> 7, h = (task >> 4) & 7, blk = task & 15; float ms[8] = {0.f, 0.f, 0.f, 0.f, 0.f, 0.f, 0.f, 0.f};
            bf16* p0 = U + (size_t)(b * T_ + blk * 256 + 32 * wave + sub) * NINP + MK_OFF + h * 128 + e8;
            v4u rv[8];
#pragma unroll
            for (int it = 0; it < 8; ++it) rv[it] = *(const v4u*)(p0 + (size_t)(it * 4) * NINP);
            asm volatile("" ::: "memory");
#pragma unroll
            for (int it = 0; it < 8; ++it) { const v4u r = rv[it]; float f[8] = {bflo(r.x), bfhi(r.x), bflo(r.y), bfhi(r.y), bflo(r.z), bfhi(r.z), bflo(r.w), bfhi(r.w)};
                float ss = 0.f;
#pragma unroll
                for (int i = 0; i < 8; ++i) ss += f[i] * f[i];
                ss += __shfl_xor(ss, 1); ss += __shfl_xor(ss, 2); ss += __shfl_xor(ss, 4); ss += __shfl_xor(ss, 8);
                const float rs = rsqrtf(ss * (1.0f / 128.0f) + EPS);
                f[0] *= rs * gk0[0]; f[1] *= rs * gk0[1]; f[2] *= rs * gk0[2]; f[3] *= rs * gk0[3]; f[4] *= rs * gk1[0]; f[5] *= rs * gk1[1]; f[6] *= rs * gk1[2]; f[7] *= rs * gk1[3];
#pragma unroll
                for (int i = 0; i < 8; ++i) ms[i] += f[i];
                v4u o; o.x = pk2(f[0], f[1]); o.y = pk2(f[2], f[3]); o.z = pk2(f[4], f[5]); o.w = pk2(f[6], f[7]);
                *(v4u*)(p0 + (size_t)(it * 4) * NINP) = o; }
#pragma unroll
            for (int i = 0; i < 8; ++i) { ms[i] += __shfl_xor(ms[i], 16); ms[i] += __shfl_xor(ms[i], 32); }
            LAS float* part = (LAS float*)lds;
            if (sub == 0) { *(LAS f32x4*)(part + wave * 128 + e8) = (f32x4){ms[0], ms[1], ms[2], ms[3]}; *(LAS f32x4*)(part + wave * 128 + e8 + 4) = (f32x4){ms[4], ms[5], ms[6], ms[7]}; }
            __syncthreads();
            if (tid < 128) { float t = 0.f;
#pragma unroll
                for (int w = 0; w < 8; ++w) t += part[w * 128 + tid];
                KMEAN[(size_t)task * 128 + tid] = t * (1.0f / 256.0f); }
            __syncthreads();
        }
    }
    SEAM(4);
    if (IN(5)) {
        constexpr int NGLA = ANCHOR_GLA ? 16 : 0;
        if (ANCHOR_GLA && (int)blockIdx.x < NGLA) {
            const int bh = blockIdx.x >> 1, b = bh >> 2, h = bh & 3, v = (blockIdx.x & 1) * 128 + (tid >> 2), kp = tid & 3;
            float S[32];
#pragma unroll
            for (int i = 0; i < 32; ++i) S[i] = 0.f;
            for (int t = 0; t < T_; ++t) {
                const size_t row = (size_t)b * T_ + t; const bf16* ur = U + row * NINP;
                const v4u* qp = (const v4u*)(ur + GQ_OFF + h * 128 + kp * 32); const v4u* kpp = (const v4u*)(ur + GK_OFF + h * 128 + kp * 32);
                const f32x4* lap = (const f32x4*)(LA + row * 512 + h * 128 + kp * 32);
                const float vv = bflo((unsigned)ur[GV_OFF + h * 256 + v]);
                float o = 0.f;
#pragma unroll
                for (int i4 = 0; i4 < 4; ++i4) { const v4u qq = qp[i4], kk = kpp[i4]; const f32x4 la0 = lap[2 * i4], la1 = lap[2 * i4 + 1];
                    const float qf[8] = {bflo(qq.x), bfhi(qq.x), bflo(qq.y), bfhi(qq.y), bflo(qq.z), bfhi(qq.z), bflo(qq.w), bfhi(qq.w)};
                    const float kf[8] = {bflo(kk.x), bfhi(kk.x), bflo(kk.y), bfhi(kk.y), bflo(kk.z), bfhi(kk.z), bflo(kk.w), bfhi(kk.w)};
                    const float lf[8] = {la0[0], la0[1], la0[2], la0[3], la1[0], la1[1], la1[2], la1[3]};
#pragma unroll
                    for (int e = 0; e < 8; ++e) { const int i = i4 * 8 + e; S[i] = __expf(lf[e]) * S[i] + kf[e] * vv; o += qf[e] * S[i]; } }
                o *= 0.08838834764831845f;
                o += __shfl_xor(o, 1); o += __shfl_xor(o, 2);
                if (kp == 0) ORAW[row * 1024 + h * 256 + v] = o;
            }
        } else if (!ANCHOR_MOBA) {
            const int p = (int)blockIdx.x - NGLA, pp = p & 127;
            const int bh = pp >> 3, xx = pp & 7, b = bh >> 3, h = bh & 7;
            if (!ANCHOR_GLA && p >= 128 && p < 256) { gla_scan((p - 128) * NTHR + tid, UPDT, DEC, SPT);
                convert_range(IL_W2GU, IL_W2D, (p - 128) * NWAVES + wave, 128 * NWAVES, a, ws, (LAS float*)(lds + wave * 16384), lane); __syncthreads(); }
            if (p < 256) { const bf16* kb = U + (size_t)(b * T_) * NINP + h * 128;
                const int qb = p < 128 ? 15 - xx : xx; const size_t row0 = (size_t)b * T_ + qb * 256;
                att::attn_body<NINP, NINP, D_, 1, 2, (MV_OFF - MK_OFF) * 2, false, true>(U + row0 * NINP + MQ_OFF + h * 128, kb + MK_OFF, MIX + row0 * D_ + 1024 + h * 128, 256 * (qb + 1), (char*)lds_raw,
                                                  nullptr, nullptr, KMEAN + (size_t)(bh * 16) * 128, qb); }
        } else {
            const int nw = (G - NGLA) * NWAVES, w0 = ((int)blockIdx.x - NGLA) * NWAVES + wave;
            LAS float* sc = (LAS float*)(lds + wave * 1024);
            for (int task = w0; task < M_ * 8; task += nw) {
                const int row = task >> 3, h = task & 7, b = row >> 12, t = row & 4095, qblk = t >> 8;
                const unsigned qq = *(const unsigned*)(U + (size_t)row * NINP + MQ_OFF + h * 128 + 2 * lane);
                const float q0 = bflo(qq) * 0.08838834764831845f, q1 = bfhi(qq) * 0.08838834764831845f;
                const float* km = KMEAN + ((size_t)(b * 8 + h) * 16) * 128 + 2 * lane;
                float gt[16];
#pragma unroll
                for (int n = 0; n < 16; ++n) { const f32x2 kv = *(const f32x2*)(km + n * 128); const float d = wave_sum(q0 * kv[0] + q1 * kv[1]); gt[n] = (n < qblk) ? d : -3e38f; }
                unsigned sel = 0;
#pragma unroll
                for (int r = 0; r < 3; ++r) { float best = -3e38f; int bi = -1;
#pragma unroll
                    for (int n = 0; n < 16; ++n) if (gt[n] > best) { best = gt[n]; bi = n; }
                    if (bi >= 0) { sel |= 1u << bi;
#pragma unroll
                        for (int n = 0; n < 16; ++n) if (n == bi) gt[n] = -3e38f; } }
                sel = __builtin_amdgcn_readfirstlane(sel);
                float m = -1e30f, l = 0.f, o0 = 0.f, o1 = 0.f;
                for (int n = 0; n < qblk; ++n) if ((sel >> n) & 1u) { const bf16* kb = U + (size_t)(b * T_ + n * 256) * NINP + h * 128;
                    attn_block<false>(kb + MK_OFF, kb + MV_OFF, NINP, 256, q0, q1, m, l, o0, o1, sc, lane); }
                { const bf16* kb = U + (size_t)(b * T_ + qblk * 256) * NINP + h * 128;
                    attn_block<false>(kb + MK_OFF, kb + MV_OFF, NINP, (t & 255) + 1, q0, q1, m, l, o0, o1, sc, lane); }
                const float il = 1.0f / l;
                *(unsigned*)(MIX + (size_t)row * D_ + 1024 + h * 128 + 2 * lane) = pk2(o0 * il, o1 * il);
            }
        }
    }
    SEAM(5);
    if (IN(6) && !ANCHOR_GLA) { for (int task = blockIdx.x; task < 512; task += G) gla_c(task, U, LA, SPT, a.in[10], MIX, lds, tid); }
    if (IN(6) && ANCHOR_GLA) {
        const float* go = a.in[10]; const f32x4 gv = *(const f32x4*)(go + 4 * lane);
        for (int task = gw; task < M_ * 4; task += NGW) {
            const int row = task >> 2, h = task & 3;
            const f32x4 o = *(const f32x4*)(ORAW + (size_t)row * 1024 + h * 256 + 4 * lane);
            const float ss = wave_sum((o[0] * o[0] + o[1] * o[1]) + (o[2] * o[2] + o[3] * o[3]));
            const float rs = rsqrtf(ss * (1.0f / 256.0f) + EPS);
            const v2u rr = *(const v2u*)(U + (size_t)row * NINP + GR_OFF + h * 256 + 4 * lane);
            const float r0 = bflo(rr.x), r1 = bfhi(rr.x), r2 = bflo(rr.y), r3 = bfhi(rr.y);
            v2u pk; pk.x = pk2(o[0] * rs * gv[0] * pg8::silu_f(r0), o[1] * rs * gv[1] * pg8::silu_f(r1)); pk.y = pk2(o[2] * rs * gv[2] * pg8::silu_f(r2), o[3] * rs * gv[3] * pg8::silu_f(r3));
            *(v2u*)(MIX + (size_t)row * D_ + h * 256 + 4 * lane) = pk;
        }
    }
    SEAM(6);
    if (IN(7)) {
        pg8::Gemm g{MIX, WOUT, M_, D_, D_}; pg8::StaticOrder S; S.init(M_, D_, G, (int)blockIdx.x);
        pg8::EpiResid E{out, out, D_, 1.0f, XN, a.in[14], SS};
        pg8::gemm_phase<pg8::EpiResid, pg8::StaticOrder, true, true>(lds, g, S, E);
    }
    SEAM(7);
    if (IN(8)) {
        { pg8::Gemm g{XN, WQ, M_, 512, D_}; pg8::StaticOrder S; S.init(M_, 512, G, (int)blockIdx.x);
          pg8::EpiScale<false> E{XQ, 512, SS, nullptr};
          pg8::gemm_phase<pg8::EpiScale<false>, pg8::StaticOrder, true, true>(lds, g, S, E); }
        { pg8::Gemm g{MEMN, WKV, MM_, 1024, D_}; pg8::StaticOrder S; S.init(MM_, 1024, G, (G - 1) - (int)blockIdx.x);
          pg8::EpiScale<false> E{MKV, 1024, nullptr, nullptr};
          pg8::gemm_phase<pg8::EpiScale<false>, pg8::StaticOrder, true, true>(lds, g, S, E); }
        if ((int)blockIdx.x >= 64 && (int)blockIdx.x < 248) convert_range(IL_W2D, IL_END, ((int)blockIdx.x - 64) * NWAVES + wave, 184 * NWAVES, a, ws, (LAS float*)(lds + wave * 16384), lane);
    }
    SEAM(8);
    if (IN(9) && !ANCHOR_XATTN) {
        for (int task = blockIdx.x; task < 128; task += G) { const int b = task >> 6, h = (task >> 4) & 3, qt = task & 15; const size_t row0 = (size_t)b * T_ + qt * 256;
            const bf16* kb = MKV + (size_t)(b * MEML) * 1024 + h * 128;
            att::attn_body<512, 1024, 512, 0, 2, 1024, true, false>(XQ + row0 * 512 + h * 128, kb, XO + row0 * 512 + h * 128, MEML, (char*)lds_raw, a.in[19], a.in[20], nullptr, 0); }
    }
    if (IN(9) && ANCHOR_XATTN) {
        const float* gq = a.in[19]; const float* gk = a.in[20];
        const float gg0 = gq[2 * lane] * gk[2 * lane] * 0.08838834764831845f, gg1 = gq[2 * lane + 1] * gk[2 * lane + 1] * 0.08838834764831845f;
        LAS float* sc = (LAS float*)(lds + wave * 1024);
        for (int task = gw; task < M_ * 4; task += NGW) {
            const int row = task >> 2, h = task & 3, b = row >> 12;
            const unsigned qq = *(const unsigned*)(XQ + (size_t)row * 512 + h * 128 + 2 * lane);
            float q0 = bflo(qq), q1 = bfhi(qq);
            const float rs = rsqrtf(wave_sum(q0 * q0 + q1 * q1) * (1.0f / 128.0f) + EPS);
            q0 *= rs * gg0; q1 *= rs * gg1;
            float m = -1e30f, l = 0.f, o0 = 0.f, o1 = 0.f;
            const bf16* kb = MKV + (size_t)(b * MEML) * 1024 + h * 128;
            attn_block<true>(kb, kb + 512, 1024, MEML, q0, q1, m, l, o0, o1, sc, lane);
            const float il = 1.0f / l;
            *(unsigned*)(XO + (size_t)row * 512 + h * 128 + 2 * lane) = pk2(o0 * il, o1 * il);
        }
    }
    SEAM(9);
    if (IN(10)) {
        pg8::Gemm g{XO, WO, M_, D_, 512}; pg8::StaticOrder S; S.init(M_, D_, G, (int)blockIdx.x);
        pg8::EpiResid E{out, out, D_, 1.0f, XN, a.in[21], SS};
        pg8::gemm_phase<pg8::EpiResid, pg8::StaticOrder, true, true>(lds, g, S, E);
    }
    SEAM(10);
    if (IN(11)) {
        pg8::Gemm g{XN, W2GU, M_, NGU, D_}; pg8::StaticOrder S; S.init(M_, NGU, G, (int)blockIdx.x);
        pg8::EpiSwiGLU E{ACT, FF_, SS};
        pg8::gemm_phase<pg8::EpiSwiGLU, pg8::StaticOrder, true, true>(lds, g, S, E);
    }
    SEAM(11);
    if (IN(12)) {
        pg8::Gemm g{ACT, W2D, M_, D_, FF_}; pg8::StaticOrder S; S.init(M_, D_, G, (int)blockIdx.x);
        pg8::EpiResid E{out, out, D_, 0.5f, nullptr, nullptr, nullptr};
        pg8::gemm_phase<pg8::EpiResid, pg8::StaticOrder, true, true>(lds, g, S, E);
    }
#undef IN
#undef SEAM
#ifdef PROBE_REP
#define IN(k) (a.lo2 <= (k) && (k) < a.hi2)
#define SEAM(k) do { if (a.lo2 <= (k) && (k) + 1 < a.hi2) xcd_barrier(bar); } while (0)

    if (IN(0)) {
        LAS float* scr = (LAS float*)(lds + wave * 16384);
        convert_range(IL_W1GU, IL_W1D, gw, NGW, a, ws, scr, lane);
        if (gw >= 768) convert_range(IL_WOUT, IL_W2GU, gw - 768, NGW - 768, a, ws, scr, lane);
        const float* g1 = a.in[2];
        for (int m = gw; m < M_; m += NGW) {
            const f32x4* xr = (const f32x4*)(x + (size_t)m * D_) + lane; f32x4 v[8]; float ss = 0.f;
#pragma unroll
            for (int j = 0; j < 8; ++j) { v[j] = xr[64 * j]; ss += (v[j][0] * v[j][0] + v[j][1] * v[j][1]) + (v[j][2] * v[j][2] + v[j][3] * v[j][3]); }
            ss = wave_sum(ss);
#pragma unroll
            for (int j = 0; j < 8; ++j) { const f32x4 gv = ((const f32x4*)g1)[lane + 64 * j]; const f32x4 w = v[j] * gv; v2u pk; pk.x = pk2(w[0], w[1]); pk.y = pk2(w[2], w[3]);
                *(v2u*)(XN + (size_t)m * D_ + 4 * lane + 256 * j) = pk; }
            if (lane < 32) SS[(size_t)m * 32 + lane] = (lane == 0) ? ss : 0.f;
        }
        const float* gm = a.in[15]; const float* mem = a.in[1];
        for (int m = gw; m < MM_; m += NGW) {
            const f32x4* xr = (const f32x4*)(mem + (size_t)m * D_) + lane; f32x4 v[8]; float ss = 0.f;
#pragma unroll
            for (int j = 0; j < 8; ++j) { v[j] = xr[64 * j]; ss += (v[j][0] * v[j][0] + v[j][1] * v[j][1]) + (v[j][2] * v[j][2] + v[j][3] * v[j][3]); }
            const float rs = rsqrtf(wave_sum(ss) * (1.0f / D_) + EPS);
#pragma unroll
            for (int j = 0; j < 8; ++j) { const f32x4 gv = ((const f32x4*)gm)[lane + 64 * j]; const f32x4 w = v[j] * gv * rs; v2u pk; pk.x = pk2(w[0], w[1]); pk.y = pk2(w[2], w[3]);
                *(v2u*)(MEMN + (size_t)m * D_ + 4 * lane + 256 * j) = pk; }
        }
        __syncthreads();
    }
    SEAM(0);
#ifdef PROBE_SYNCS
    for (int i_ = 0; i_ < PROBE_SYNCS; ++i_) xcd_barrier(bar);
#endif
    if (IN(1)) {
        pg8::Gemm g{XN, W1GU, M_, NGU, D_}; pg8::StaticOrder S; S.init(M_, NGU, G, (int)blockIdx.x);
        pg8::EpiSwiGLU E{ACT, FF_, SS};
        pg8::gemm_phase<pg8::EpiSwiGLU, pg8::StaticOrder, true, true>(lds, g, S, E);
        if ((int)blockIdx.x >= 128) convert_range(IL_W1D, IL_WOUT, ((int)blockIdx.x - 128) * NWAVES + wave, (G - 128) * NWAVES, a, ws, (LAS float*)(lds + wave * 16384), lane);
    }
    SEAM(1);
    if (IN(2)) {
        pg8::Gemm g{ACT, W1D, M_, D_, FF_}; pg8::StaticOrder S; S.init(M_, D_, G, (int)blockIdx.x);
        pg8::EpiResid E{x, out, D_, 0.5f, XN, a.in[6], SS};
        pg8::gemm_phase<pg8::EpiResid, pg8::StaticOrder, true, true>(lds, g, S, E);
    }
    SEAM(2);
    if (IN(3)) {
        pg8::Gemm g{XN, WIN, M_, NU, D_}; pg8::StaticOrder S; S.init(M_, NU, G, (int)blockIdx.x);
        pg8::EpiScale<false> E{U, NINP, SS, nullptr};
        pg8::gemm_phase<pg8::EpiScale<false>, pg8::StaticOrder, true, true>(lds, g, S, E);
        {
            const bf16* WLR = WIN + (size_t)NU * D_; const int l15 = lane & 15, lq = lane >> 4;
            LAS float* lrp = (LAS float*)lds;
            LAS float* rsl = (LAS float*)(lds + 16384);
            for (int rb = blockIdx.x; rb < M_ / 32; rb += G) { const size_t row0 = (size_t)rb * 32;
                f32x4 la[2] = {(f32x4){0.f, 0.f, 0.f, 0.f}, (f32x4){0.f, 0.f, 0.f, 0.f}};
#pragma unroll
                for (int half = 0; half < 2; ++half) { bf16x8_t Bf[4], Af[4][2];
#pragma unroll
                    for (int kk = 0; kk < 4; ++kk) { const int ko = (wave * 8 + half * 4 + kk) * 32 + 8 * lq;
                        Bf[kk] = *(const bf16x8_t*)(WLR + (size_t)l15 * D_ + ko);
#pragma unroll
                        for (int mt = 0; mt < 2; ++mt) Af[kk][mt] = *(const bf16x8_t*)(XN + (row0 + mt * 16 + l15) * D_ + ko); }
                    asm volatile("" ::: "memory");
#pragma unroll
                    for (int kk = 0; kk < 4; ++kk)
#pragma unroll
                        for (int mt = 0; mt < 2; ++mt) la[mt] = __builtin_amdgcn_mfma_f32_16x16x32_bf16(Af[kk][mt], Bf[kk], la[mt], 0, 0, 0); }
#pragma unroll
                for (int mt = 0; mt < 2; ++mt)
#pragma unroll
                    for (int r = 0; r < 4; ++r) lrp[wave * 512 + (mt * 16 + lq * 4 + r) * 16 + l15] = la[mt][r];
                if (tid < 32) { const f32x4* sp = (const f32x4*)(SS + (row0 + tid) * 32); float t = 0.f;
#pragma unroll
                    for (int j = 0; j < 8; ++j) { const f32x4 v = sp[j]; t += (v[0] + v[1]) + (v[2] + v[3]); }
                    rsl[tid] = rsqrtf(t * (1.0f / D_) + EPS); }
                __syncthreads();
                { float t = 0.f;
#pragma unroll
                  for (int w = 0; w < 8; ++w) t += lrp[w * 512 + tid];
                  LR[row0 * 16 + tid] = t * rsl[tid >> 4]; }
                __syncthreads(); }
        }
    }
    SEAM(3);
    if (IN(4)) {
        const float* w2 = a.in[8]; const float* b2 = a.in[9];
        if (!ANCHOR_GLA) { for (int task = blockIdx.x; task < 512; task += G) gla_a(task, U, LR, w2, b2, LA, DEC, UPDT, lds, tid); }
        if (ANCHOR_GLA) for (int idx = blockIdx.x * NTHR + tid; idx < M_ * 512; idx += G * NTHR) {
            const int row = idx >> 9, c = idx & 511; const float* lr = LR + (size_t)row * 16; float acc = b2[c];
#pragma unroll
            for (int j = 0; j < 16; ++j) acc += lr[j] * w2[j * 512 + c];
            const float ls = fminf(acc, 0.f) - log1pf(__expf(-fabsf(acc)));
            LA[idx] = ls * (1.0f / 16.0f);
        }
        const float* gq = a.in[11]; const float* gk = a.in[12];
        const int e8 = (lane & 15) * 8, sub = lane >> 4;
        f32x4 gq0 = *(const f32x4*)(gq + e8), gq1 = *(const f32x4*)(gq + e8 + 4), gk0 = *(const f32x4*)(gk + e8), gk1 = *(const f32x4*)(gk + e8 + 4);
        v4u qv[4][2];
#pragma unroll
        for (int rr = 0; rr < 4; ++rr)
#pragma unroll
            for (int j = 0; j < 2; ++j) qv[rr][j] = *(const v4u*)(U + (size_t)(gw + rr * NGW) * NINP + MQ_OFF + (sub + 4 * j) * 128 + e8);
        asm volatile("" ::: "memory");
#pragma unroll
        for (int rr = 0; rr < 4; ++rr) { const int row = gw + rr * NGW;
#pragma unroll
            for (int j = 0; j < 2; ++j) { const int hh = sub + 4 * j; bf16* p = U + (size_t)row * NINP + MQ_OFF + hh * 128 + e8;
                const v4u r = qv[rr][j]; float f[8] = {bflo(r.x), bfhi(r.x), bflo(r.y), bfhi(r.y), bflo(r.z), bfhi(r.z), bflo(r.w), bfhi(r.w)};
                float ss = 0.f;
#pragma unroll
                for (int i = 0; i < 8; ++i) ss += f[i] * f[i];
                ss += __shfl_xor(ss, 1); ss += __shfl_xor(ss, 2); ss += __shfl_xor(ss, 4); ss += __shfl_xor(ss, 8);
                const float rs = rsqrtf(ss * (1.0f / 128.0f) + EPS);
                v4u o; o.x = pk2(f[0] * rs * gq0[0], f[1] * rs * gq0[1]); o.y = pk2(f[2] * rs * gq0[2], f[3] * rs * gq0[3]); o.z = pk2(f[4] * rs * gq1[0], f[5] * rs * gq1[1]); o.w = pk2(f[6] * rs * gq1[2], f[7] * rs * gq1[3]);
                *(v4u*)p = o; }
        }
        for (int task = blockIdx.x; task < B_ * 8 * 16; task += G) {
            const int b = task >> 7, h = (task >> 4) & 7, blk = task & 15; float ms[8] = {0.f, 0.f, 0.f, 0.f, 0.f, 0.f, 0.f, 0.f};
            bf16* p0 = U + (size_t)(b * T_ + blk * 256 + 32 * wave + sub) * NINP + MK_OFF + h * 128 + e8;
            v4u rv[8];
#pragma unroll
            for (int it = 0; it < 8; ++it) rv[it] = *(const v4u*)(p0 + (size_t)(it * 4) * NINP);
            asm volatile("" ::: "memory");
#pragma unroll
            for (int it = 0; it < 8; ++it) { const v4u r = rv[it]; float f[8] = {bflo(r.x), bfhi(r.x), bflo(r.y), bfhi(r.y), bflo(r.z), bfhi(r.z), bflo(r.w), bfhi(r.w)};
                float ss = 0.f;
#pragma unroll
                for (int i = 0; i < 8; ++i) ss += f[i] * f[i];
                ss += __shfl_xor(ss, 1); ss += __shfl_xor(ss, 2); ss += __shfl_xor(ss, 4); ss += __shfl_xor(ss, 8);
                const float rs = rsqrtf(ss * (1.0f / 128.0f) + EPS);
                f[0] *= rs * gk0[0]; f[1] *= rs * gk0[1]; f[2] *= rs * gk0[2]; f[3] *= rs * gk0[3]; f[4] *= rs * gk1[0]; f[5] *= rs * gk1[1]; f[6] *= rs * gk1[2]; f[7] *= rs * gk1[3];
#pragma unroll
                for (int i = 0; i < 8; ++i) ms[i] += f[i];
                v4u o; o.x = pk2(f[0], f[1]); o.y = pk2(f[2], f[3]); o.z = pk2(f[4], f[5]); o.w = pk2(f[6], f[7]);
                *(v4u*)(p0 + (size_t)(it * 4) * NINP) = o; }
#pragma unroll
            for (int i = 0; i < 8; ++i) { ms[i] += __shfl_xor(ms[i], 16); ms[i] += __shfl_xor(ms[i], 32); }
            LAS float* part = (LAS float*)lds;
            if (sub == 0) { *(LAS f32x4*)(part + wave * 128 + e8) = (f32x4){ms[0], ms[1], ms[2], ms[3]}; *(LAS f32x4*)(part + wave * 128 + e8 + 4) = (f32x4){ms[4], ms[5], ms[6], ms[7]}; }
            __syncthreads();
            if (tid < 128) { float t = 0.f;
#pragma unroll
                for (int w = 0; w < 8; ++w) t += part[w * 128 + tid];
                KMEAN[(size_t)task * 128 + tid] = t * (1.0f / 256.0f); }
            __syncthreads();
        }
    }
    SEAM(4);
    if (IN(5)) {
        constexpr int NGLA = ANCHOR_GLA ? 16 : 0;
        if (ANCHOR_GLA && (int)blockIdx.x < NGLA) {
            const int bh = blockIdx.x >> 1, b = bh >> 2, h = bh & 3, v = (blockIdx.x & 1) * 128 + (tid >> 2), kp = tid & 3;
            float S[32];
#pragma unroll
            for (int i = 0; i < 32; ++i) S[i] = 0.f;
            for (int t = 0; t < T_; ++t) {
                const size_t row = (size_t)b * T_ + t; const bf16* ur = U + row * NINP;
                const v4u* qp = (const v4u*)(ur + GQ_OFF + h * 128 + kp * 32); const v4u* kpp = (const v4u*)(ur + GK_OFF + h * 128 + kp * 32);
                const f32x4* lap = (const f32x4*)(LA + row * 512 + h * 128 + kp * 32);
                const float vv = bflo((unsigned)ur[GV_OFF + h * 256 + v]);
                float o = 0.f;
#pragma unroll
                for (int i4 = 0; i4 < 4; ++i4) { const v4u qq = qp[i4], kk = kpp[i4]; const f32x4 la0 = lap[2 * i4], la1 = lap[2 * i4 + 1];
                    const float qf[8] = {bflo(qq.x), bfhi(qq.x), bflo(qq.y), bfhi(qq.y), bflo(qq.z), bfhi(qq.z), bflo(qq.w), bfhi(qq.w)};
                    const float kf[8] = {bflo(kk.x), bfhi(kk.x), bflo(kk.y), bfhi(kk.y), bflo(kk.z), bfhi(kk.z), bflo(kk.w), bfhi(kk.w)};
                    const float lf[8] = {la0[0], la0[1], la0[2], la0[3], la1[0], la1[1], la1[2], la1[3]};
#pragma unroll
                    for (int e = 0; e < 8; ++e) { const int i = i4 * 8 + e; S[i] = __expf(lf[e]) * S[i] + kf[e] * vv; o += qf[e] * S[i]; } }
                o *= 0.08838834764831845f;
                o += __shfl_xor(o, 1); o += __shfl_xor(o, 2);
                if (kp == 0) ORAW[row * 1024 + h * 256 + v] = o;
            }
        } else if (!ANCHOR_MOBA) {
            const int p = (int)blockIdx.x - NGLA, pp = p & 127;
            const int bh = pp >> 3, xx = pp & 7, b = bh >> 3, h = bh & 7;
            if (!ANCHOR_GLA && p >= 128 && p < 256) { gla_scan((p - 128) * NTHR + tid, UPDT, DEC, SPT);
                convert_range(IL_W2GU, IL_W2D, (p - 128) * NWAVES + wave, 128 * NWAVES, a, ws, (LAS float*)(lds + wave * 16384), lane); __syncthreads(); }
            if (p < 256) { const bf16* kb = U + (size_t)(b * T_) * NINP + h * 128;
                const int qb = p < 128 ? 15 - xx : xx; const size_t row0 = (size_t)b * T_ + qb * 256;
                att::attn_body<NINP, NINP, D_, 1, 2, (MV_OFF - MK_OFF) * 2, false, true>(U + row0 * NINP + MQ_OFF + h * 128, kb + MK_OFF, MIX + row0 * D_ + 1024 + h * 128, 256 * (qb + 1), (char*)lds_raw,
                                                  nullptr, nullptr, KMEAN + (size_t)(bh * 16) * 128, qb); }
        } else {
            const int nw = (G - NGLA) * NWAVES, w0 = ((int)blockIdx.x - NGLA) * NWAVES + wave;
            LAS float* sc = (LAS float*)(lds + wave * 1024);
            for (int task = w0; task < M_ * 8; task += nw) {
                const int row = task >> 3, h = task & 7, b = row >> 12, t = row & 4095, qblk = t >> 8;
                const unsigned qq = *(const unsigned*)(U + (size_t)row * NINP + MQ_OFF + h * 128 + 2 * lane);
                const float q0 = bflo(qq) * 0.08838834764831845f, q1 = bfhi(qq) * 0.08838834764831845f;
                const float* km = KMEAN + ((size_t)(b * 8 + h) * 16) * 128 + 2 * lane;
                float gt[16];
#pragma unroll
                for (int n = 0; n < 16; ++n) { const f32x2 kv = *(const f32x2*)(km + n * 128); const float d = wave_sum(q0 * kv[0] + q1 * kv[1]); gt[n] = (n < qblk) ? d : -3e38f; }
                unsigned sel = 0;
#pragma unroll
                for (int r = 0; r < 3; ++r) { float best = -3e38f; int bi = -1;
#pragma unroll
                    for (int n = 0; n < 16; ++n) if (gt[n] > best) { best = gt[n]; bi = n; }
                    if (bi >= 0) { sel |= 1u << bi;
#pragma unroll
                        for (int n = 0; n < 16; ++n) if (n == bi) gt[n] = -3e38f; } }
                sel = __builtin_amdgcn_readfirstlane(sel);
                float m = -1e30f, l = 0.f, o0 = 0.f, o1 = 0.f;
                for (int n = 0; n < qblk; ++n) if ((sel >> n) & 1u) { const bf16* kb = U + (size_t)(b * T_ + n * 256) * NINP + h * 128;
                    attn_block<false>(kb + MK_OFF, kb + MV_OFF, NINP, 256, q0, q1, m, l, o0, o1, sc, lane); }
                { const bf16* kb = U + (size_t)(b * T_ + qblk * 256) * NINP + h * 128;
                    attn_block<false>(kb + MK_OFF, kb + MV_OFF, NINP, (t & 255) + 1, q0, q1, m, l, o0, o1, sc, lane); }
                const float il = 1.0f / l;
                *(unsigned*)(MIX + (size_t)row * D_ + 1024 + h * 128 + 2 * lane) = pk2(o0 * il, o1 * il);
            }
        }
    }
    SEAM(5);
    if (IN(6) && !ANCHOR_GLA) { for (int task = blockIdx.x; task < 512; task += G) gla_c(task, U, LA, SPT, a.in[10], MIX, lds, tid); }
    if (IN(6) && ANCHOR_GLA) {
        const float* go = a.in[10]; const f32x4 gv = *(const f32x4*)(go + 4 * lane);
        for (int task = gw; task < M_ * 4; task += NGW) {
            const int row = task >> 2, h = task & 3;
            const f32x4 o = *(const f32x4*)(ORAW + (size_t)row * 1024 + h * 256 + 4 * lane);
            const float ss = wave_sum((o[0] * o[0] + o[1] * o[1]) + (o[2] * o[2] + o[3] * o[3]));
            const float rs = rsqrtf(ss * (1.0f / 256.0f) + EPS);
            const v2u rr = *(const v2u*)(U + (size_t)row * NINP + GR_OFF + h * 256 + 4 * lane);
            const float r0 = bflo(rr.x), r1 = bfhi(rr.x), r2 = bflo(rr.y), r3 = bfhi(rr.y);
            v2u pk; pk.x = pk2(o[0] * rs * gv[0] * pg8::silu_f(r0), o[1] * rs * gv[1] * pg8::silu_f(r1)); pk.y = pk2(o[2] * rs * gv[2] * pg8::silu_f(r2), o[3] * rs * gv[3] * pg8::silu_f(r3));
            *(v2u*)(MIX + (size_t)row * D_ + h * 256 + 4 * lane) = pk;
        }
    }
    SEAM(6);
    if (IN(7)) {
        pg8::Gemm g{MIX, WOUT, M_, D_, D_}; pg8::StaticOrder S; S.init(M_, D_, G, (int)blockIdx.x);
        pg8::EpiResid E{out, out, D_, 1.0f, XN, a.in[14], SS};
        pg8::gemm_phase<pg8::EpiResid, pg8::StaticOrder, true, true>(lds, g, S, E);
    }
    SEAM(7);
    if (IN(8)) {
        { pg8::Gemm g{XN, WQ, M_, 512, D_}; pg8::StaticOrder S; S.init(M_, 512, G, (int)blockIdx.x);
          pg8::EpiScale<false> E{XQ, 512, SS, nullptr};
          pg8::gemm_phase<pg8::EpiScale<false>, pg8::StaticOrder, true, true>(lds, g, S, E); }
        { pg8::Gemm g{MEMN, WKV, MM_, 1024, D_}; pg8::StaticOrder S; S.init(MM_, 1024, G, (G - 1) - (int)blockIdx.x);
          pg8::EpiScale<false> E{MKV, 1024, nullptr, nullptr};
          pg8::gemm_phase<pg8::EpiScale<false>, pg8::StaticOrder, true, true>(lds, g, S, E); }
        if ((int)blockIdx.x >= 64 && (int)blockIdx.x < 248) convert_range(IL_W2D, IL_END, ((int)blockIdx.x - 64) * NWAVES + wave, 184 * NWAVES, a, ws, (LAS float*)(lds + wave * 16384), lane);
    }
    SEAM(8);
    if (IN(9) && !ANCHOR_XATTN) {
        for (int task = blockIdx.x; task < 128; task += G) { const int b = task >> 6, h = (task >> 4) & 3, qt = task & 15; const size_t row0 = (size_t)b * T_ + qt * 256;
            const bf16* kb = MKV + (size_t)(b * MEML) * 1024 + h * 128;
            att::attn_body<512, 1024, 512, 0, 2, 1024, true, false>(XQ + row0 * 512 + h * 128, kb, XO + row0 * 512 + h * 128, MEML, (char*)lds_raw, a.in[19], a.in[20], nullptr, 0); }
    }
    if (IN(9) && ANCHOR_XATTN) {
        const float* gq = a.in[19]; const float* gk = a.in[20];
        const float gg0 = gq[2 * lane] * gk[2 * lane] * 0.08838834764831845f, gg1 = gq[2 * lane + 1] * gk[2 * lane + 1] * 0.08838834764831845f;
        LAS float* sc = (LAS float*)(lds + wave * 1024);
        for (int task = gw; task < M_ * 4; task += NGW) {
            const int row = task >> 2, h = task & 3, b = row >> 12;
            const unsigned qq = *(const unsigned*)(XQ + (size_t)row * 512 + h * 128 + 2 * lane);
            float q0 = bflo(qq), q1 = bfhi(qq);
            const float rs = rsqrtf(wave_sum(q0 * q0 + q1 * q1) * (1.0f / 128.0f) + EPS);
            q0 *= rs * gg0; q1 *= rs * gg1;
            float m = -1e30f, l = 0.f, o0 = 0.f, o1 = 0.f;
            const bf16* kb = MKV + (size_t)(b * MEML) * 1024 + h * 128;
            attn_block<true>(kb, kb + 512, 1024, MEML, q0, q1, m, l, o0, o1, sc, lane);
            const float il = 1.0f / l;
            *(unsigned*)(XO + (size_t)row * 512 + h * 128 + 2 * lane) = pk2(o0 * il, o1 * il);
        }
    }
    SEAM(9);
    if (IN(10)) {
        pg8::Gemm g{XO, WO, M_, D_, 512}; pg8::StaticOrder S; S.init(M_, D_, G, (int)blockIdx.x);
        pg8::EpiResid E{out, out, D_, 1.0f, XN, a.in[21], SS};
        pg8::gemm_phase<pg8::EpiResid, pg8::StaticOrder, true, true>(lds, g, S, E);
    }
    SEAM(10);
    if (IN(11)) {
        pg8::Gemm g{XN, W2GU, M_, NGU, D_}; pg8::StaticOrder S; S.init(M_, NGU, G, (int)blockIdx.x);
        pg8::EpiSwiGLU E{ACT, FF_, SS};
        pg8::gemm_phase<pg8::EpiSwiGLU, pg8::StaticOrder, true, true>(lds, g, S, E);
    }
    SEAM(11);
    if (IN(12)) {
        pg8::Gemm g{ACT, W2D, M_, D_, FF_}; pg8::StaticOrder S; S.init(M_, D_, G, (int)blockIdx.x);
        pg8::EpiResid E{out, out, D_, 0.5f, nullptr, nullptr, nullptr};
        pg8::gemm_phase<pg8::EpiResid, pg8::StaticOrder, true, true>(lds, g, S, E);
    }
#undef IN
#undef SEAM
#endif
}

extern "C" void kernel_launch(void* const* d_in, const int* in_sizes, int n_in, void* d_out, int out_size, void* d_ws, size_t ws_size, hipStream_t stream) {
    static int grid = 0;
    if (grid == 0) {
        if (n_in != 25 || in_sizes[0] != M_ * D_ || out_size != M_ * D_ || ws_size < WS_END) { fprintf(stderr, "kernel_launch: unexpected shapes (n_in %d, in0 %d, out %d, ws %zu < %zu); nothing launched\n", n_in, n_in > 0 ? in_sizes[0] : -1, out_size, ws_size, (size_t)WS_END); grid = -1; return; }
        int dev = 0, cus = 0, per_cu = 0;
        if (hipGetDevice(&dev) != hipSuccess || hipDeviceGetAttribute(&cus, hipDeviceAttributeMultiprocessorCount, dev) != hipSuccess) { fprintf(stderr, "kernel_launch: device query failed\n"); grid = -1; return; }
        if (hipFuncSetAttribute((const void*)hymba_fwd, hipFuncAttributeMaxDynamicSharedMemorySize, LDS_BYTES) != hipSuccess) { fprintf(stderr, "kernel_launch: hipFuncSetAttribute failed\n"); grid = -1; return; }
        if (hipOccupancyMaxActiveBlocksPerMultiprocessor(&per_cu, (const void*)hymba_fwd, NTHR, LDS_BYTES) != hipSuccess || per_cu < 1) { fprintf(stderr, "kernel_launch: occupancy query says %d blocks per CU\n", per_cu); per_cu = 1; }
        (void)hipGetLastError();
        grid = cus * 1;
        fprintf(stderr, "kernel_launch: grid %d (cus %d, per_cu %d)\n", grid, cus, per_cu);
    }
    if (grid < 0) return;
    Args a{};
    for (int i = 0; i < 25; ++i) a.in[i] = (const float*)d_in[i];
    a.out = (float*)d_out; a.ws = (unsigned char*)d_ws;
#ifdef PROBE_REP
    a.lo1 = 0; a.hi1 = PROBE_REP + 1; a.lo2 = PROBE_REP; a.hi2 = NPH;
#else
    a.lo1 = 0; a.hi1 = NPH; a.lo2 = 0; a.hi2 = 0;
#endif
    if (hipMemsetAsync(d_ws, 0, 16384, stream) != hipSuccess) { fprintf(stderr, "kernel_launch: hipMemsetAsync failed\n"); return; }
    void* args[] = {&a};
    const hipError_t e = hipLaunchCooperativeKernel((const void*)hymba_fwd, dim3(grid), dim3(NTHR), args, LDS_BYTES, stream);
    if (e != hipSuccess) fprintf(stderr, "kernel_launch: cooperative launch failed: %s (grid %d)\n", hipGetErrorString(e), grid);
}
```

Before: 1.729 ms.

## Fold RMSNorm gains into weights and keep residual stream in bf16 XN buffer

RMSNorm gain vectors are folded into the bf16 weight conversion, so the GEMM epilogues no longer multiply by gains. The residual stream now stays as a single bf16 buffer (XN) that serves both as the residual and as the next GEMM's input, replacing the separate fp32 out plus bf16 XN writes. Only the final down-projection writes fp32 output. The change also moves the low-rank gate projection into phase 4 behind an added XCD barrier and relocates the SPT workspace, trading residual precision (bf16 accumulation across sublayers) for less epilogue memory traffic.

```diff
diff --git a/kernel.hip b/kernel.hip
--- a/kernel.hip
+++ b/kernel.hip
@@ -85,6 +85,33 @@
                         if (XN) { const f32x4 gv = *(const f32x4*)(gain + col0 + c); const f32x4 w = o * gv;
                             u32x2 pk; pk.x = cvt_pk_bf16(w[0], w[1]); pk.y = cvt_pk_bf16(w[2], w[3]); *(u32x2*)(XN + off + c) = pk;
                             ssq += (o[0] * o[0] + o[1] * o[1]) + (o[2] * o[2] + o[3] * o[3]); } }
+                if (SS) { ssq += __shfl_xor(ssq, 16); ssq += __shfl_xor(ssq, 32); if (fq == 0) SS[(size_t)row * 32 + u.pn * 4 + wc] = ssq; }
+                asm volatile("" ::: "memory");
+            }
+    }
+};
+
+template <bool BASEBF, bool OUTF32> struct EpiRes2 {
+    static constexpr bool PERM = false, AFTER_DRAIN = false;
+    const void* base; void* out; int ldc; float alpha; float* SS;
+    __device__ __forceinline__ void operator()(const f32x4 (&acc)[2][2][4][2], const Unit& u, int wr, int wc, int fr, int fq) const {
+        const int row0 = u.pm * BM + wr * 64 + fr, col0 = u.pn * BM + wc * 32 + 4 * fq;
+#pragma unroll
+        for (int ai = 0; ai < 2; ++ai)
+#pragma unroll
+            for (int m = 0; m < 4; ++m) {
+                const int row = row0 + ai * HALF + m * 16; const size_t off = (size_t)row * ldc + col0; float ssq = 0.f;
+#pragma unroll
+                for (int bj = 0; bj < 2; ++bj)
+#pragma unroll
+                    for (int n = 0; n < 2; ++n) { const int c = bj * HALF + n * 16; f32x4 b;
+                        if (BASEBF) { const u32x2 r = *(const u32x2*)((const bf16_t*)base + off + c);
+                            b = (f32x4){__builtin_bit_cast(float, r.x << 16), __builtin_bit_cast(float, r.x & 0xffff0000u), __builtin_bit_cast(float, r.y << 16), __builtin_bit_cast(float, r.y & 0xffff0000u)}; }
+                        else b = *(const f32x4*)((const float*)base + off + c);
+                        const f32x4 o = b + acc[ai][bj][m][n] * alpha;
+                        if (OUTF32) *(f32x4*)((float*)out + off + c) = o;
+                        else { u32x2 pk; pk.x = cvt_pk_bf16(o[0], o[1]); pk.y = cvt_pk_bf16(o[2], o[3]); *(u32x2*)((bf16_t*)out + off + c) = pk; }
+                        ssq += (o[0] * o[0] + o[1] * o[1]) + (o[2] * o[2] + o[3] * o[3]); }
                 if (SS) { ssq += __shfl_xor(ssq, 16); ssq += __shfl_xor(ssq, 32); if (fq == 0) SS[(size_t)row * 32 + u.pn * 4 + wc] = ssq; }
                 asm volatile("" ::: "memory");
             }
@@ -255,7 +282,7 @@
 constexpr size_t WS_XN = 174 * MiB, WS_MEMN = 206 * MiB, WS_SS = 208 * MiB;
 constexpr size_t WS_ACT = 209 * MiB;
 constexpr size_t WS_XQ = WS_ACT, WS_XO = WS_ACT + 8 * MiB, WS_MKV = WS_ACT + 16 * MiB;
-constexpr size_t WS_LR = 309 * MiB, WS_LA = 310 * MiB, WS_MIX = 326 * MiB, WS_KMEAN = 358 * MiB, WS_END = 359 * MiB;
+constexpr size_t WS_LR = 309 * MiB, WS_LA = 310 * MiB, WS_MIX = 326 * MiB, WS_KMEAN = 358 * MiB, WS_SPT = 359 * MiB, WS_END = 391 * MiB;
 constexpr int LDS_BYTES = 147456;
 
 #define LAS __attribute__((address_space(3)))
@@ -592,22 +619,22 @@
     }
     __syncthreads();
 }
-struct Item { const float* W; bf16* WT; int K, N, k0, n0, drow; };
+struct Item { const float* W; bf16* WT; const float* g; int K, N, k0, n0, drow; };
 constexpr int IT_GU = (D_ / 64) * (FF_ / 128), IT_DN = (FF_ / 64) * (D_ / 128), IT_IN = (D_ / 64) * (NINP / 128), IT_OUT = (D_ / 64) * (D_ / 128), IT_Q = (D_ / 64) * (512 / 128), IT_KV = (D_ / 64) * (1024 / 128), IT_O = (512 / 64) * (D_ / 128);
 constexpr int IL_W1GU = 0, IL_W1D = 2 * IT_GU, IL_WIN = IL_W1D + IT_DN, IL_WOUT = IL_WIN + IT_IN, IL_WQ = IL_WOUT + IT_OUT, IL_WKV = IL_WQ + IT_Q, IL_WO = IL_WKV + IT_KV, IL_W2GU = IL_WO + IT_O, IL_W2D = IL_W2GU + 2 * IT_GU, IL_END = IL_W2D + IT_DN;
 __device__ __forceinline__ void decode_item(int r, const Args& a, unsigned char* ws, Item& it) {
-    const float* W; bf16* WT; int K, N, NP, mode = 0;
-    if (r < IL_W1D) { const bool up = r >= IT_GU; r -= up ? IT_GU : 0; W = a.in[up ? 4 : 3]; WT = (bf16*)(ws + WS_W1GU); K = D_; N = FF_; NP = FF_; mode = up ? 2 : 1; }
+    const float* W; bf16* WT; const float* gg = nullptr; int K, N, NP, mode = 0;
+    if (r < IL_W1D) { const bool up = r >= IT_GU; r -= up ? IT_GU : 0; W = a.in[up ? 4 : 3]; gg = a.in[2]; WT = (bf16*)(ws + WS_W1GU); K = D_; N = FF_; NP = FF_; mode = up ? 2 : 1; }
     else if (r < IL_WIN) { r -= IL_W1D; W = a.in[5]; WT = (bf16*)(ws + WS_W1D); K = FF_; N = D_; NP = D_; }
-    else if (r < IL_WOUT) { r -= IL_WIN; W = a.in[7]; WT = (bf16*)(ws + WS_WIN); K = D_; N = NIN; NP = NINP; }
+    else if (r < IL_WOUT) { r -= IL_WIN; W = a.in[7]; gg = a.in[6]; WT = (bf16*)(ws + WS_WIN); K = D_; N = NIN; NP = NINP; }
     else if (r < IL_WQ) { r -= IL_WOUT; W = a.in[13]; WT = (bf16*)(ws + WS_WOUT); K = D_; N = D_; NP = D_; }
-    else if (r < IL_WKV) { r -= IL_WQ; W = a.in[16]; WT = (bf16*)(ws + WS_WQ); K = D_; N = 512; NP = 512; }
+    else if (r < IL_WKV) { r -= IL_WQ; W = a.in[16]; gg = a.in[14]; WT = (bf16*)(ws + WS_WQ); K = D_; N = 512; NP = 512; }
     else if (r < IL_WO) { r -= IL_WKV; W = a.in[17]; WT = (bf16*)(ws + WS_WKV); K = D_; N = 1024; NP = 1024; }
     else if (r < IL_W2GU) { r -= IL_WO; W = a.in[18]; WT = (bf16*)(ws + WS_WO); K = 512; N = D_; NP = D_; }
-    else if (r < IL_W2D) { r -= IL_W2GU; const bool up = r >= IT_GU; r -= up ? IT_GU : 0; W = a.in[up ? 23 : 22]; WT = (bf16*)(ws + WS_W2GU); K = D_; N = FF_; NP = FF_; mode = up ? 2 : 1; }
+    else if (r < IL_W2D) { r -= IL_W2GU; const bool up = r >= IT_GU; r -= up ? IT_GU : 0; W = a.in[up ? 23 : 22]; gg = a.in[21]; WT = (bf16*)(ws + WS_W2GU); K = D_; N = FF_; NP = FF_; mode = up ? 2 : 1; }
     else { r -= IL_W2D; W = a.in[24]; WT = (bf16*)(ws + WS_W2D); K = FF_; N = D_; NP = D_; }
     const int nblk = NP / 128, kb = r / nblk, nb = r - kb * nblk, n0 = nb * 128;
-    it.W = W; it.WT = WT; it.K = K; it.N = N; it.k0 = kb * 64; it.n0 = n0;
+    it.W = W; it.WT = WT; it.g = gg; it.K = K; it.N = N; it.k0 = kb * 64; it.n0 = n0;
     it.drow = mode ? nb * 256 + (mode == 2 ? 128 : 0) : n0;
 }
 __device__ __forceinline__ void item_convert(const Item& it, int lane) {
@@ -619,6 +646,9 @@
     if (!ok) {
 #pragma unroll
         for (int i = 0; i < 64; ++i) v[i] = (f32x2){0.f, 0.f}; }
+    if (it.g) {
+#pragma unroll
+        for (int i = 0; i < 64; ++i) v[i] = v[i] * it.g[it.k0 + i]; }
     int dr = it.drow + 2 * lane;
     if (it.N == NIN) dr = nn < 3072 ? nn : (nn < 3088 ? 6144 + (nn - 3072) : (nn < NIN ? nn - 16 : nn));
     bf16* o0 = it.WT + (size_t)dr * it.K + it.k0; bf16* o1 = o0 + it.K;
@@ -660,7 +690,7 @@
 
 typedef short bf16x8_t __attribute__((ext_vector_type(8)));
 constexpr int KTS = 72, QS = 136;
-constexpr size_t WS_UPDT = WS_W1GU, WS_SPT = WS_XN, WS_DEC = WS_KMEAN + 512 * 1024;
+constexpr size_t WS_UPDT = WS_W1GU, WS_DEC = WS_KMEAN + 512 * 1024;
 __device__ __forceinline__ float logsig(float x) { return fminf(x, 0.f) - log1pf(__expf(-fabsf(x))); }
 __device__ __forceinline__ void load_vt(const bf16* U, size_t row0, int vcol, LAS bf16* VTw, int lane) {
     const v4u* p = (const v4u*)(U + (row0 + lane) * NINP + vcol);
@@ -851,7 +881,7 @@
             for (int j = 0; j < 8; ++j) { v[j] = xr[64 * j]; ss += (v[j][0] * v[j][0] + v[j][1] * v[j][1]) + (v[j][2] * v[j][2] + v[j][3] * v[j][3]); }
             ss = wave_sum(ss);
 #pragma unroll
-            for (int j = 0; j < 8; ++j) { const f32x4 gv = ((const f32x4*)g1)[lane + 64 * j]; const f32x4 w = v[j] * gv; v2u pk; pk.x = pk2(w[0], w[1]); pk.y = pk2(w[2], w[3]);
+            for (int j = 0; j < 8; ++j) { const f32x4 w = v[j]; v2u pk; pk.x = pk2(w[0], w[1]); pk.y = pk2(w[2], w[3]);
                 *(v2u*)(XN + (size_t)m * D_ + 4 * lane + 256 * j) = pk; }
             if (lane < 32) SS[(size_t)m * 32 + lane] = (lane == 0) ? ss : 0.f;
         }
@@ -880,14 +910,18 @@
     SEAM(1);
     if (IN(2)) {
         pg8::Gemm g{ACT, W1D, M_, D_, FF_}; pg8::StaticOrder S; S.init(M_, D_, G, (int)blockIdx.x);
-        pg8::EpiResid E{x, out, D_, 0.5f, XN, a.in[6], SS};
-        pg8::gemm_phase<pg8::EpiResid, pg8::StaticOrder, true, true>(lds, g, S, E);
+        pg8::EpiRes2<false, false> E{x, XN, D_, 0.5f, SS};
+        pg8::gemm_phase<pg8::EpiRes2<false, false>, pg8::StaticOrder, true, true>(lds, g, S, E);
     }
     SEAM(2);
     if (IN(3)) {
         pg8::Gemm g{XN, WIN, M_, NU, D_}; pg8::StaticOrder S; S.init(M_, NU, G, (int)blockIdx.x);
         pg8::EpiScale<false> E{U, NINP, SS, nullptr};
         pg8::gemm_phase<pg8::EpiScale<false>, pg8::StaticOrder, true, true>(lds, g, S, E);
+    }
+    SEAM(3);
+    if (IN(4)) {
+        const float* w2 = a.in[8]; const float* b2 = a.in[9];
         {
             const bf16* WLR = WIN + (size_t)NU * D_; const int l15 = lane & 15, lq = lane >> 4;
             LAS float* lrp = (LAS float*)lds;
@@ -920,11 +954,8 @@
                   for (int w = 0; w < 8; ++w) t += lrp[w * 512 + tid];
                   LR[row0 * 16 + tid] = t * rsl[tid >> 4]; }
                 __syncthreads(); }
-        }
-    }
-    SEAM(3);
-    if (IN(4)) {
-        const float* w2 = a.in[8]; const float* b2 = a.in[9];
+            xcd_barrier(bar);
+        }
         if (!ANCHOR_GLA) { for (int task = blockIdx.x; task < 512; task += G) gla_a(task, U, LR, w2, b2, LA, DEC, UPDT, lds, tid); }
         if (ANCHOR_GLA) for (int idx = blockIdx.x * NTHR + tid; idx < M_ * 512; idx += G * NTHR) {
             const int row = idx >> 9, c = idx & 511; const float* lr = LR + (size_t)row * 16; float acc = b2[c];
@@ -1068,8 +1099,8 @@
     SEAM(6);
     if (IN(7)) {
         pg8::Gemm g{MIX, WOUT, M_, D_, D_}; pg8::StaticOrder S; S.init(M_, D_, G, (int)blockIdx.x);
-        pg8::EpiResid E{out, out, D_, 1.0f, XN, a.in[14], SS};
-        pg8::gemm_phase<pg8::EpiResid, pg8::StaticOrder, true, true>(lds, g, S, E);
+        pg8::EpiRes2<true, false> E{XN, XN, D_, 1.0f, SS};
+        pg8::gemm_phase<pg8::EpiRes2<true, false>, pg8::StaticOrder, true, true>(lds, g, S, E);
     }
     SEAM(7);
     if (IN(8)) {
@@ -1107,8 +1138,8 @@
     SEAM(9);
     if (IN(10)) {
         pg8::Gemm g{XO, WO, M_, D_, 512}; pg8::StaticOrder S; S.init(M_, D_, G, (int)blockIdx.x);
-        pg8::EpiResid E{out, out, D_, 1.0f, XN, a.in[21], SS};
-        pg8::gemm_phase<pg8::EpiResid, pg8::StaticOrder, true, true>(lds, g, S, E);
+        pg8::EpiRes2<true, false> E{XN, XN, D_, 1.0f, SS};
+        pg8::gemm_phase<pg8::EpiRes2<true, false>, pg8::StaticOrder, true, true>(lds, g, S, E);
     }
     SEAM(10);
     if (IN(11)) {
@@ -1119,8 +1150,8 @@
     SEAM(11);
     if (IN(12)) {
         pg8::Gemm g{ACT, W2D, M_, D_, FF_}; pg8::StaticOrder S; S.init(M_, D_, G, (int)blockIdx.x);
-        pg8::EpiResid E{out, out, D_, 0.5f, nullptr, nullptr, nullptr};
-        pg8::gemm_phase<pg8::EpiResid, pg8::StaticOrder, true, true>(lds, g, S, E);
+        pg8::EpiRes2<true, true> E{XN, out, D_, 0.5f, nullptr};
+        pg8::gemm_phase<pg8::EpiRes2<true, true>, pg8::StaticOrder, true, true>(lds, g, S, E);
     }
 #undef IN
 #undef SEAM
@@ -1139,7 +1170,7 @@
             for (int j = 0; j < 8; ++j) { v[j] = xr[64 * j]; ss += (v[j][0] * v[j][0] + v[j][1] * v[j][1]) + (v[j][2] * v[j][2] + v[j][3] * v[j][3]); }
             ss = wave_sum(ss);
 #pragma unroll
-            for (int j = 0; j < 8; ++j) { const f32x4 gv = ((const f32x4*)g1)[lane + 64 * j]; const f32x4 w = v[j] * gv; v2u pk; pk.x = pk2(w[0], w[1]); pk.y = pk2(w[2], w[3]);
+            for (int j = 0; j < 8; ++j) { const f32x4 w = v[j]; v2u pk; pk.x = pk2(w[0], w[1]); pk.y = pk2(w[2], w[3]);
                 *(v2u*)(XN + (size_t)m * D_ + 4 * lane + 256 * j) = pk; }
             if (lane < 32) SS[(size_t)m * 32 + lane] = (lane == 0) ? ss : 0.f;
         }
@@ -1168,14 +1199,18 @@
     SEAM(1);
     if (IN(2)) {
         pg8::Gemm g{ACT, W1D, M_, D_, FF_}; pg8::StaticOrder S; S.init(M_, D_, G, (int)blockIdx.x);
-        pg8::EpiResid E{x, out, D_, 0.5f, XN, a.in[6], SS};
-        pg8::gemm_phase<pg8::EpiResid, pg8::StaticOrder, true, true>(lds, g, S, E);
+        pg8::EpiRes2<false, false> E{x, XN, D_, 0.5f, SS};
+        pg8::gemm_phase<pg8::EpiRes2<false, false>, pg8::StaticOrder, true, true>(lds, g, S, E);
     }
     SEAM(2);
     if (IN(3)) {
         pg8::Gemm g{XN, WIN, M_, NU, D_}; pg8::StaticOrder S; S.init(M_, NU, G, (int)blockIdx.x);
         pg8::EpiScale<false> E{U, NINP, SS, nullptr};
         pg8::gemm_phase<pg8::EpiScale<false>, pg8::StaticOrder, true, true>(lds, g, S, E);
+    }
+    SEAM(3);
+    if (IN(4)) {
+        const float* w2 = a.in[8]; const float* b2 = a.in[9];
         {
             const bf16* WLR = WIN + (size_t)NU * D_; const int l15 = lane & 15, lq = lane >> 4;
             LAS float* lrp = (LAS float*)lds;
@@ -1208,11 +1243,8 @@
                   for (int w = 0; w < 8; ++w) t += lrp[w * 512 + tid];
                   LR[row0 * 16 + tid] = t * rsl[tid >> 4]; }
                 __syncthreads(); }
-        }
-    }
-    SEAM(3);
-    if (IN(4)) {
-        const float* w2 = a.in[8]; const float* b2 = a.in[9];
+            xcd_barrier(bar);
+        }
         if (!ANCHOR_GLA) { for (int task = blockIdx.x; task < 512; task += G) gla_a(task, U, LR, w2, b2, LA, DEC, UPDT, lds, tid); }
         if (ANCHOR_GLA) for (int idx = blockIdx.x * NTHR + tid; idx < M_ * 512; idx += G * NTHR) {
             const int row = idx >> 9, c = idx & 511; const float* lr = LR + (size_t)row * 16; float acc = b2[c];
@@ -1356,8 +1388,8 @@
     SEAM(6);
     if (IN(7)) {
         pg8::Gemm g{MIX, WOUT, M_, D_, D_}; pg8::StaticOrder S; S.init(M_, D_, G, (int)blockIdx.x);
-        pg8::EpiResid E{out, out, D_, 1.0f, XN, a.in[14], SS};
-        pg8::gemm_phase<pg8::EpiResid, pg8::StaticOrder, true, true>(lds, g, S, E);
+        pg8::EpiRes2<true, false> E{XN, XN, D_, 1.0f, SS};
+        pg8::gemm_phase<pg8::EpiRes2<true, false>, pg8::StaticOrder, true, true>(lds, g, S, E);
     }
     SEAM(7);
     if (IN(8)) {
@@ -1395,8 +1427,8 @@
     SEAM(9);
     if (IN(10)) {
         pg8::Gemm g{XO, WO, M_, D_, 512}; pg8::StaticOrder S; S.init(M_, D_, G, (int)blockIdx.x);
-        pg8::EpiResid E{out, out, D_, 1.0f, XN, a.in[21], SS};
-        pg8::gemm_phase<pg8::EpiResid, pg8::StaticOrder, true, true>(lds, g, S, E);
+        pg8::EpiRes2<true, false> E{XN, XN, D_, 1.0f, SS};
+        pg8::gemm_phase<pg8::EpiRes2<true, false>, pg8::StaticOrder, true, true>(lds, g, S, E);
     }
     SEAM(10);
     if (IN(11)) {
@@ -1407,8 +1439,8 @@
     SEAM(11);
     if (IN(12)) {
         pg8::Gemm g{ACT, W2D, M_, D_, FF_}; pg8::StaticOrder S; S.init(M_, D_, G, (int)blockIdx.x);
-        pg8::EpiResid E{out, out, D_, 0.5f, nullptr, nullptr, nullptr};
-        pg8::gemm_phase<pg8::EpiResid, pg8::StaticOrder, true, true>(lds, g, S, E);
+        pg8::EpiRes2<true, true> E{XN, out, D_, 0.5f, nullptr};
+        pg8::gemm_phase<pg8::EpiRes2<true, true>, pg8::StaticOrder, true, true>(lds, g, S, E);
     }
 #undef IN
 #undef SEAM
```

Result: faster. 1.644 ms (-4.9%).
